# Performance work log

Measured on AMD Instinct MI355X. Metric: run time of the kernel, lower is better.

## Reference

```python
"""Hybrid diffusion / flow-matching trunk: one inference step serving two request groups with shared weights.

Layer i uses token mixer (i mod 3): 0 = differential attention, 1 = bidirectional RWKV-7 time mixing,
2 = windowed grouped-query attention with a per-head sink logit. Every layer is followed by a dense
squared-ReLU MLP. Every sub-layer: pre-RMSNorm, adaLN shift/scale from SiLU(cond) @ ada_w, gated residual.
Context tokens use cond = c_ctx and read only context tokens; latent tokens use cond = c and read
all cached context tokens plus latent tokens (2-D axial rotary on latent q/k only).

Inputs:
  x_prompt   (BATCH, SEQ, D_MODEL)          context tokens of new requests (group i)
  x_sample   (DEC_BATCH, DEC_SEQ, D_MODEL)  noisy latent tokens on a GRID_W-wide grid (group ii)
  cache_da_k / cache_da_v (DEC_BATCH, N_LAYERS_DA, PAST_LEN, DA_HEADS, 2*DA_HEAD_DIM)
  state_rwkv (DEC_BATCH, N_LAYERS_RWKV, 2, RWKV_HEADS, RWKV_HEAD, RWKV_HEAD)   [fwd, bwd] final context states
  cache_swa_k / cache_swa_v (DEC_BATCH, N_LAYERS_SWA, PAST_LEN, SWA_KV_HEADS, SWA_HEAD_DIM)
  c (DEC_BATCH, D_MODEL) conditioning vectors; c_ctx (D_MODEL,) learned context conditioning; weights.
Outputs (tuple):
  y_prompt (BATCH, SEQ, D_MODEL), y_sample (DEC_BATCH, DEC_SEQ, D_MODEL),
  new_da_k, new_da_v (BATCH, N_LAYERS_DA, SEQ, DA_HEADS, 2*DA_HEAD_DIM),
  new_state_rwkv (BATCH, N_LAYERS_RWKV, 2, RWKV_HEADS, RWKV_HEAD, RWKV_HEAD),
  new_swa_k, new_swa_v (BATCH, N_LAYERS_SWA, SEQ, SWA_KV_HEADS, SWA_HEAD_DIM).
"""
import math
import jax, jax.numpy as jnp
from jax import lax

D_MODEL = 1024
BATCH = 32
SEQ = 256
DEPTH = 4
DEC_BATCH = 2
DEC_SEQ = 2048
PAST_LEN = 256

GRID_W = 64
N_MIXERS = 3
N_LAYERS_DA = (DEPTH + 2) // 3
N_LAYERS_RWKV = (DEPTH + 1) // 3
N_LAYERS_SWA = DEPTH // 3
Q_BLOCK = 128
ROPE_BASE = 10000.0
NORM_EPS = 1e-6
D_FF = 4 * D_MODEL
NEG_INF = -1e30
DA_HEAD_DIM = 64
DA_HEADS = D_MODEL // (2 * DA_HEAD_DIM)
RWKV_HEAD = 64
RWKV_HEADS = D_MODEL // RWKV_HEAD
RWKV_DECAY_LORA = 64
RWKV_ICLR_LORA = 64
RWKV_GATE_LORA = 128
RWKV_GN_EPS = 64e-5
SWA_HEAD_DIM = 64
SWA_HEADS = D_MODEL // SWA_HEAD_DIM
SWA_KV_HEADS = SWA_HEADS // 4
SWA_GROUP = SWA_HEADS // SWA_KV_HEADS
WINDOW = 128


f32 = jnp.float32


def rms_norm(x, gain=None):
    xf = x.astype(f32)
    y = xf * lax.rsqrt(jnp.mean(xf * xf, axis=-1, keepdims=True) + NORM_EPS)
    if gain is not None:
        y = y * gain.astype(f32)
    return y.astype(x.dtype)


def modulation(cond, ada_w, ada_b):
    m = jax.nn.silu(cond) @ ada_w + ada_b
    return jnp.split(m[:, None, :], 6, axis=-1)


def adaln(x, shift, scale):
    return rms_norm(x) * (1 + scale) + shift


def squared_relu_mlp(h, w1, w2):
    return jnp.square(jax.nn.relu(h @ w1)) @ w2


def axial_rope(n_tok, head_dim):
    n_rows = n_tok // GRID_W
    rows = jnp.broadcast_to(jnp.arange(n_rows, dtype=f32)[:, None], (n_rows, GRID_W)).reshape(-1)
    cols = jnp.broadcast_to(jnp.arange(GRID_W, dtype=f32)[None, :], (n_rows, GRID_W)).reshape(-1)
    n_freq = head_dim // 4
    inv = ROPE_BASE ** (-jnp.arange(n_freq, dtype=f32) / n_freq)
    ang = jnp.concatenate([rows[:, None] * inv, cols[:, None] * inv], axis=-1)
    return jnp.cos(ang), jnp.sin(ang)


def apply_rope(x, cos, sin):
    shape = (cos.shape[0],) + (1,) * (x.ndim - 3) + (cos.shape[1],)
    cos = cos.reshape(shape)
    sin = sin.reshape(shape)
    x1, x2 = jnp.split(x.astype(f32), 2, axis=-1)
    return jnp.concatenate([x1 * cos - x2 * sin, x2 * cos + x1 * sin], axis=-1).astype(x.dtype)


def map_query_blocks(fn, q):
    b, t = q.shape[:2]
    nb = t // Q_BLOCK
    qb = jnp.moveaxis(q.reshape(b, nb, Q_BLOCK, *q.shape[2:]), 1, 0)
    out = jnp.moveaxis(lax.map(fn, qb), 0, 1)
    return out.reshape(b, t, *out.shape[3:])


def da_project(h, p):
    b, t, _ = h.shape
    q, k, v = jnp.split(h @ p['wqkv'], 3, axis=-1)
    q = rms_norm(q.reshape(b, t, DA_HEADS, 2, DA_HEAD_DIM), p['q_norm'])
    k = rms_norm(k.reshape(b, t, DA_HEADS, 2, DA_HEAD_DIM), p['k_norm'])
    v = v.reshape(b, t, DA_HEADS, 2 * DA_HEAD_DIM)
    return q, k, v


def da_lambda_value(lam, lam_init):
    lp = lam.astype(f32)
    return jnp.exp(jnp.sum(lp[0] * lp[1])) - jnp.exp(jnp.sum(lp[2] * lp[3])) + lam_init


def diff_attention(q, k, v, lam):
    scale = DA_HEAD_DIM ** -0.5

    def block(qb):
        s = jnp.einsum('bqhmd,bshmd->bhmqs', qb, k).astype(f32) * scale
        pr = jax.nn.softmax(s, axis=-1)
        pr = pr[:, :, 0] - lam * pr[:, :, 1]
        return jnp.einsum('bhqs,bshe->bqhe', pr, v).astype(v.dtype)

    return map_query_blocks(block, q)


def da_output(o, p, lam_init):
    b, t = o.shape[:2]
    o = rms_norm(o, p['subln']) * (1.0 - lam_init)
    return o.reshape(b, t, -1) @ p['wo']


def da_context(h, p, lam_init):
    b, t, _ = h.shape
    q, k, v = da_project(h, p)
    lam = da_lambda_value(p['lam'], lam_init)
    o = diff_attention(q, k, v, lam)
    return da_output(o, p, lam_init), k.reshape(b, t, DA_HEADS, 2 * DA_HEAD_DIM), v


def da_latent(h, ctx_k, ctx_v, cos, sin, p, lam_init):
    b = h.shape[0]
    q, k, v = da_project(h, p)
    q = apply_rope(q, cos, sin)
    k = apply_rope(k, cos, sin)
    n_ctx = ctx_k.shape[1]
    keys = jnp.concatenate([ctx_k.reshape(b, n_ctx, DA_HEADS, 2, DA_HEAD_DIM).astype(k.dtype), k], axis=1)
    vals = jnp.concatenate([ctx_v.astype(v.dtype), v], axis=1)
    lam = da_lambda_value(p['lam'], lam_init)
    o = diff_attention(q, keys, vals, lam)
    return da_output(o, p, lam_init)


def swa_project(h, p):
    b, t, _ = h.shape
    nq = SWA_HEADS * SWA_HEAD_DIM
    nk = SWA_KV_HEADS * SWA_HEAD_DIM
    q, k, v = jnp.split(h @ p['wqkv'], [nq, nq + nk], axis=-1)
    q = rms_norm(q.reshape(b, t, SWA_KV_HEADS, SWA_GROUP, SWA_HEAD_DIM), p['q_norm'])
    k = rms_norm(k.reshape(b, t, SWA_KV_HEADS, SWA_HEAD_DIM), p['k_norm'])
    v = v.reshape(b, t, SWA_KV_HEADS, SWA_HEAD_DIM)
    return q, k, v


def swa_context(h, p):
    b, t, _ = h.shape
    q, k, v = swa_project(h, p)
    scale = SWA_HEAD_DIM ** -0.5
    sink = p['sink'].astype(f32).reshape(SWA_KV_HEADS, SWA_GROUP)

    def block(qb):
        s = jnp.einsum('bqjgd,bsjd->bjgqs', qb, k).astype(f32) * scale
        sk = jnp.broadcast_to(sink[None, :, :, None, None], s.shape[:-1] + (1,))
        pr = jax.nn.softmax(jnp.concatenate([s, sk], axis=-1), axis=-1)[..., :-1]
        return jnp.einsum('bjgqs,bsjd->bqjgd', pr, v).astype(v.dtype)

    o = map_query_blocks(block, q)
    return o.reshape(b, t, -1) @ p['wo'], k, v


def swa_latent(h, ctx_k, ctx_v, cos, sin, p):
    b, t, _ = h.shape
    q, k, v = swa_project(h, p)
    q = apply_rope(q, cos, sin)
    k = apply_rope(k, cos, sin)
    scale = SWA_HEAD_DIM ** -0.5
    nb = t // WINDOW
    qb = q.reshape(b, nb, WINDOW, SWA_KV_HEADS, SWA_GROUP, SWA_HEAD_DIM)
    pad = ((0, 0), (WINDOW, WINDOW), (0, 0), (0, 0))
    kp = jnp.pad(k, pad).reshape(b, nb + 2, WINDOW, SWA_KV_HEADS, SWA_HEAD_DIM)
    vp = jnp.pad(v, pad).reshape(b, nb + 2, WINDOW, SWA_KV_HEADS, SWA_HEAD_DIM)
    kband = jnp.concatenate([kp[:, :-2], kp[:, 1:-1], kp[:, 2:]], axis=2)
    vband = jnp.concatenate([vp[:, :-2], vp[:, 1:-1], vp[:, 2:]], axis=2)
    s_loc = jnp.einsum('bnqjgd,bnsjd->bnjgqs', qb, kband).astype(f32) * scale
    qi = jnp.arange(WINDOW)[:, None]
    si = jnp.arange(3 * WINDOW)[None, :]
    rel = si - qi
    in_window = (rel >= 0) & (rel <= 2 * WINDOW)
    key_pos = (jnp.arange(nb)[:, None, None] - 1) * WINDOW + si[None]
    valid = in_window[None] & (key_pos >= 0) & (key_pos < t)
    s_loc = jnp.where(valid[None, :, None, None], s_loc, NEG_INF)
    s_ctx = jnp.einsum('bnqjgd,bljd->bnjgql', qb, ctx_k.astype(q.dtype)).astype(f32) * scale
    sink = p['sink'].astype(f32).reshape(SWA_KV_HEADS, SWA_GROUP)
    sk = jnp.broadcast_to(sink[None, None, :, :, None, None], s_loc.shape[:-1] + (1,))
    n_ctx = ctx_k.shape[1]
    pr = jax.nn.softmax(jnp.concatenate([s_ctx, s_loc, sk], axis=-1), axis=-1)
    o = (jnp.einsum('bnjgql,bljd->bnqjgd', pr[..., :n_ctx], ctx_v.astype(f32))
         + jnp.einsum('bnjgqs,bnsjd->bnqjgd', pr[..., n_ctx:n_ctx + 3 * WINDOW], vband))
    return o.reshape(b, t, -1).astype(h.dtype) @ p['wo']


def token_shift_delta(x):
    xp = jnp.pad(x, ((0, 0), (1, 1), (0, 0)))
    return 0.5 * (xp[:, :-2] + xp[:, 2:]) - x


def wkv_scan(s0, r, w, k, v, a, bb, reverse):
    seq = tuple(jnp.moveaxis(z.astype(f32), 1, 0) for z in (r, w, k, v, a, bb))

    def step(s, inp):
        rt, wt, kt, vt, at, bt = inp
        sa = jnp.einsum('bhvk,bhk->bhv', s, at)
        s = s * wt[:, :, None, :] + sa[..., None] * bt[:, :, None, :] + vt[..., None] * kt[:, :, None, :]
        return s, jnp.einsum('bhvk,bhk->bhv', s, rt)

    s_fin, ys = lax.scan(step, s0.astype(f32), seq, reverse=reverse)
    return s_fin, jnp.moveaxis(ys, 0, 1)


def rwkv_mixer(h, s0, p):
    b, t, d = h.shape
    heads = lambda z: z.reshape(*z.shape[:-1], RWKV_HEADS, RWKV_HEAD)
    xx = token_shift_delta(h)
    xs = h[None] + xx[None] * p['mu'][:, None, None, :]
    r, k, v = jnp.einsum('mbtd,mde->mbte', xs[:3], p['wrkv'])
    xw, xa, xg = xs[3], xs[4], xs[5]
    w_lora = jnp.einsum('zbtr,zrd->zbtd', jnp.tanh(jnp.einsum('btd,zdr->zbtr', xw, p['w1'])), p['w2'])
    w_log = -jax.nn.softplus(-(p['w0'][:, None, None, :] + w_lora).astype(f32)) - 0.5
    decay = jnp.exp(-jnp.exp(w_log))
    a_lora = jnp.einsum('zbtr,zrd->zbtd', jnp.einsum('btd,zdr->zbtr', xa, p['a1']), p['a2'])
    a = jax.nn.sigmoid((p['a0'][:, None, None, :] + a_lora).astype(f32))
    g = jax.nn.sigmoid(xg @ p['g1']) @ p['g2']
    kk = heads((k * p['k_k']).astype(f32))
    kk = kk * lax.rsqrt(jnp.maximum(jnp.sum(kk * kk, axis=-1, keepdims=True), 1e-24))
    kd = heads(k.astype(f32)[None] * (1 + (a - 1) * p['k_a'].astype(f32)))
    b_vec = kk[None] * heads(a)
    r_h = heads(r.astype(f32))
    v_h = heads(v.astype(f32))
    s_f, y_f = wkv_scan(s0[:, 0], r_h, heads(decay[0]), kd[0], v_h, -kk, b_vec[0], False)
    s_b, y_b = wkv_scan(s0[:, 1], r_h, heads(decay[1]), kd[1], v_h, -kk, b_vec[1], True)
    y = y_f + y_b
    mu = jnp.mean(y, axis=-1, keepdims=True)
    var = jnp.mean(jnp.square(y - mu), axis=-1, keepdims=True)
    y = (y - mu) * lax.rsqrt(var + RWKV_GN_EPS) * heads(p['ln_w'].astype(f32)) + heads(p['ln_b'].astype(f32))
    bonus = jnp.sum(r_h[None] * kd * p['r_k'].astype(f32), axis=-1, keepdims=True).sum(axis=0) * v_h
    out = ((y + bonus).reshape(b, t, d).astype(h.dtype) * g) @ p['wo']
    return out, jnp.stack([s_f, s_b], axis=1).astype(h.dtype)


def setup_inputs(seed: int = 0) -> dict:
    key = jax.random.key(seed)
    ks = iter(jax.random.split(key, 64))
    D = D_MODEL

    def nrm(shape, scale):
        return scale * jax.random.normal(next(ks), shape, f32)

    def uni(shape, lo, hi):
        return jax.random.uniform(next(ks), shape, f32, lo, hi)

    nq = SWA_HEADS * SWA_HEAD_DIM
    return {
        'x_prompt': nrm((BATCH, SEQ, D), 1.0),
        'x_sample': nrm((DEC_BATCH, DEC_SEQ, D), 1.0),
        'cache_da_k': nrm((DEC_BATCH, N_LAYERS_DA, PAST_LEN, DA_HEADS, 2 * DA_HEAD_DIM), 1.0),
        'cache_da_v': nrm((DEC_BATCH, N_LAYERS_DA, PAST_LEN, DA_HEADS, 2 * DA_HEAD_DIM), 1.0),
        'state_rwkv': nrm((DEC_BATCH, N_LAYERS_RWKV, 2, RWKV_HEADS, RWKV_HEAD, RWKV_HEAD), 1.0),
        'cache_swa_k': nrm((DEC_BATCH, N_LAYERS_SWA, PAST_LEN, SWA_KV_HEADS, SWA_HEAD_DIM), 1.0),
        'cache_swa_v': nrm((DEC_BATCH, N_LAYERS_SWA, PAST_LEN, SWA_KV_HEADS, SWA_HEAD_DIM), 1.0),
        'c': nrm((DEC_BATCH, D), 1.0),
        'c_ctx': nrm((D,), 1.0),
        'ada_w': nrm((DEPTH, D, 6 * D), 0.5 * D ** -0.5),
        'ada_b': nrm((DEPTH, 6 * D), 0.02),
        'mlp_w1': nrm((DEPTH, D, D_FF), D ** -0.5),
        'mlp_w2': nrm((DEPTH, D_FF, D), D_FF ** -0.5),
        'da_wqkv': nrm((N_LAYERS_DA, D, 3 * D), D ** -0.5),
        'da_q_norm': 1.0 + nrm((N_LAYERS_DA, DA_HEAD_DIM), 0.02),
        'da_k_norm': 1.0 + nrm((N_LAYERS_DA, DA_HEAD_DIM), 0.02),
        'da_lambda': nrm((N_LAYERS_DA, 4, DA_HEAD_DIM), 0.1),
        'da_subln': 1.0 + nrm((N_LAYERS_DA, 2 * DA_HEAD_DIM), 0.02),
        'da_wo': nrm((N_LAYERS_DA, D, D), D ** -0.5),
        'rwkv_mu': uni((N_LAYERS_RWKV, 6, D), 0.0, 1.0),
        'rwkv_wrkv': nrm((N_LAYERS_RWKV, 3, D, D), D ** -0.5),
        'rwkv_w0': uni((N_LAYERS_RWKV, 2, D), -6.0, 1.0),
        'rwkv_w1': nrm((N_LAYERS_RWKV, 2, D, RWKV_DECAY_LORA), D ** -0.5),
        'rwkv_w2': nrm((N_LAYERS_RWKV, 2, RWKV_DECAY_LORA, D), 0.5 * RWKV_DECAY_LORA ** -0.5),
        'rwkv_a0': nrm((N_LAYERS_RWKV, 2, D), 0.1),
        'rwkv_a1': nrm((N_LAYERS_RWKV, 2, D, RWKV_ICLR_LORA), D ** -0.5),
        'rwkv_a2': nrm((N_LAYERS_RWKV, 2, RWKV_ICLR_LORA, D), 0.5 * RWKV_ICLR_LORA ** -0.5),
        'rwkv_g1': nrm((N_LAYERS_RWKV, D, RWKV_GATE_LORA), D ** -0.5),
        'rwkv_g2': nrm((N_LAYERS_RWKV, RWKV_GATE_LORA, D), RWKV_GATE_LORA ** -0.5),
        'rwkv_k_k': 0.85 + nrm((N_LAYERS_RWKV, D), 0.02),
        'rwkv_k_a': 1.0 + nrm((N_LAYERS_RWKV, D), 0.02),
        'rwkv_r_k': nrm((N_LAYERS_RWKV, RWKV_HEADS, RWKV_HEAD), 0.1),
        'rwkv_ln_w': 1.0 + nrm((N_LAYERS_RWKV, D), 0.02),
        'rwkv_ln_b': nrm((N_LAYERS_RWKV, D), 0.02),
        'rwkv_wo': nrm((N_LAYERS_RWKV, D, D), D ** -0.5),
        'swa_wqkv': nrm((N_LAYERS_SWA, D, nq + 2 * SWA_KV_HEADS * SWA_HEAD_DIM), D ** -0.5),
        'swa_q_norm': 1.0 + nrm((N_LAYERS_SWA, SWA_HEAD_DIM), 0.02),
        'swa_k_norm': 1.0 + nrm((N_LAYERS_SWA, SWA_HEAD_DIM), 0.02),
        'swa_sink': nrm((N_LAYERS_SWA, SWA_HEADS), 0.5),
        'swa_wo': nrm((N_LAYERS_SWA, nq, D), nq ** -0.5),
    }


def reference(x_prompt, x_sample, cache_da_k, cache_da_v, state_rwkv, cache_swa_k, cache_swa_v, c,
              c_ctx, ada_w, ada_b, mlp_w1, mlp_w2,
              da_wqkv, da_q_norm, da_k_norm, da_lambda, da_subln, da_wo,
              rwkv_mu, rwkv_wrkv, rwkv_w0, rwkv_w1, rwkv_w2, rwkv_a0, rwkv_a1, rwkv_a2,
              rwkv_g1, rwkv_g2, rwkv_k_k, rwkv_k_a, rwkv_r_k, rwkv_ln_w, rwkv_ln_b, rwkv_wo,
              swa_wqkv, swa_q_norm, swa_k_norm, swa_sink, swa_wo):
    x_ctx = x_prompt
    x_lat = x_sample
    n_lat = x_sample.shape[1]
    cos_da, sin_da = axial_rope(n_lat, DA_HEAD_DIM)
    cos_swa, sin_swa = axial_rope(n_lat, SWA_HEAD_DIM)
    b_ctx = x_prompt.shape[0]
    da_k_list, da_v_list, rwkv_list, swa_k_list, swa_v_list = [], [], [], [], []
    for i in range(DEPTH):
        kind = i % N_MIXERS
        j = i // N_MIXERS
        sh_m_c, sc_m_c, g_m_c, sh_f_c, sc_f_c, g_f_c = modulation(c_ctx[None, :], ada_w[i], ada_b[i])
        sh_m_l, sc_m_l, g_m_l, sh_f_l, sc_f_l, g_f_l = modulation(c, ada_w[i], ada_b[i])
        h_ctx = adaln(x_ctx, sh_m_c, sc_m_c)
        h_lat = adaln(x_lat, sh_m_l, sc_m_l)
        if kind == 0:
            p = {'wqkv': da_wqkv[j], 'q_norm': da_q_norm[j], 'k_norm': da_k_norm[j],
                 'lam': da_lambda[j], 'subln': da_subln[j], 'wo': da_wo[j]}
            lam_init = 0.8 - 0.6 * math.exp(-0.3 * i)
            o_ctx, k_new, v_new = da_context(h_ctx, p, lam_init)
            o_lat = da_latent(h_lat, cache_da_k[:, j], cache_da_v[:, j], cos_da, sin_da, p, lam_init)
            da_k_list.append(k_new)
            da_v_list.append(v_new)
        elif kind == 1:
            p = {'mu': rwkv_mu[j], 'wrkv': rwkv_wrkv[j], 'w0': rwkv_w0[j], 'w1': rwkv_w1[j],
                 'w2': rwkv_w2[j], 'a0': rwkv_a0[j], 'a1': rwkv_a1[j], 'a2': rwkv_a2[j],
                 'g1': rwkv_g1[j], 'g2': rwkv_g2[j], 'k_k': rwkv_k_k[j], 'k_a': rwkv_k_a[j],
                 'r_k': rwkv_r_k[j], 'ln_w': rwkv_ln_w[j], 'ln_b': rwkv_ln_b[j], 'wo': rwkv_wo[j]}
            s_zero = jnp.zeros((b_ctx, 2, RWKV_HEADS, RWKV_HEAD, RWKV_HEAD), f32)
            o_ctx, s_new = rwkv_mixer(h_ctx, s_zero, p)
            o_lat, _ = rwkv_mixer(h_lat, state_rwkv[:, j], p)
            rwkv_list.append(s_new)
        else:
            p = {'wqkv': swa_wqkv[j], 'q_norm': swa_q_norm[j], 'k_norm': swa_k_norm[j],
                 'sink': swa_sink[j], 'wo': swa_wo[j]}
            o_ctx, k_new, v_new = swa_context(h_ctx, p)
            o_lat = swa_latent(h_lat, cache_swa_k[:, j], cache_swa_v[:, j], cos_swa, sin_swa, p)
            swa_k_list.append(k_new)
            swa_v_list.append(v_new)
        x_ctx = x_ctx + g_m_c * o_ctx
        x_lat = x_lat + g_m_l * o_lat
        x_ctx = x_ctx + g_f_c * squared_relu_mlp(adaln(x_ctx, sh_f_c, sc_f_c), mlp_w1[i], mlp_w2[i])
        x_lat = x_lat + g_f_l * squared_relu_mlp(adaln(x_lat, sh_f_l, sc_f_l), mlp_w1[i], mlp_w2[i])
    new_da_k = jnp.stack(da_k_list, axis=1)
    new_da_v = jnp.stack(da_v_list, axis=1)
    new_state_rwkv = jnp.stack(rwkv_list, axis=1)
    new_swa_k = jnp.stack(swa_k_list, axis=1)
    new_swa_v = jnp.stack(swa_v_list, axis=1)
    return (x_ctx, x_lat, new_da_k, new_da_v, new_state_rwkv, new_swa_k, new_swa_v)
```

## Files before the change

### kernel.hip

```cpp
#include <hip/hip_runtime.h>
#include <hip/hip_cooperative_groups.h>
#include <cstdio>
#include <cstdint>
namespace cg = cooperative_groups;
#define DI __device__ __forceinline__
namespace pg8 {
#define PG8_LAS __attribute__((address_space(3)))
typedef unsigned short bf16_t;
typedef short bf16x8 __attribute__((ext_vector_type(8)));
typedef float f32x4 __attribute__((ext_vector_type(4)));
typedef unsigned u32x4 __attribute__((ext_vector_type(4)));
constexpr int BM = 256, BK = 64, HALF = 128, HTB = HALF * BK * 2  , STAGE_BYTES = 8 * HTB, NXCD = 8, WGM = 8;

__host__ __device__ __forceinline__ int lds_byte(int r, int c) { const int st = (r >> 4) * 2 + (c >> 5), rr = r & 15, cc = c & 31, ob = rr * 64 + cc * 2; return st * 1024 + (ob ^ (((ob >> 9) & 1) << 5)); }
__host__ __device__ __forceinline__ void stage_rc(int b, int& R, int& C) { const int st = b / 1024, sb = b % 1024, swz = sb ^ (((sb >> 9) & 1) << 5); R = (st >> 1) * 16 + swz / 64; C = (st & 1) * 32 + (swz % 64) / 2; }
__host__ __device__ __forceinline__ int perm32(int rho) { const int n = rho >> 4, i = rho & 15; return 8 * (i >> 2) + 4 * n + (i & 3); }

struct Unit { int pm, pn; };
struct Gemm { const bf16_t* A; const bf16_t* Bt; int lda, ldb, M, N, K; };

struct StaticOrder {
    int nM, nN, nwg, G, c;
    __host__ __device__ void init(int M, int N, int G_, int c_) { nM = M / BM; nN = N / BM; nwg = nM * nN; G = G_; c = c_; }
    __host__ __device__ bool next(int i, Unit& u) const {
        const long L = (long)i * G + c; if (L >= nwg) return false;
        int wgid = (int)L; { const int q = nwg / NXCD, r = nwg % NXCD, xcd = wgid % NXCD, off = wgid / NXCD; wgid = (xcd < r ? xcd * (q + 1) : r * (q + 1) + (xcd - r) * q) + off; }
        const int nig = WGM * nN, gid = wgid / nig, fm = gid * WGM, gsz = (nM - fm) < WGM ? (nM - fm) : WGM;
        u.pm = fm + ((wgid % nig) % gsz); u.pn = (wgid % nig) / gsz; return true;
    }
    __device__ __forceinline__ void a_ready(const Unit&) const {}
    __device__ __forceinline__ void done(const Unit&) const {}
};


template <class Epi, class Sched, bool ALIGN_EPI = false, bool SP2 = false>
__device__ __forceinline__ void gemm_phase(PG8_LAS unsigned char* lds, const Gemm g, const Sched& S, const Epi& E, const int tid) {
    const int wid = __builtin_amdgcn_readfirstlane(tid >> 6), lane = tid & 63, wr = wid >> 2, wc = wid & 3, fr = lane & 15, fq = lane >> 4;
    const int K = g.K, nt = K / BK;
    unsigned voffA[2], voffB[2];
#pragma unroll
    for (int i = 0; i < 2; ++i) { int R, C; stage_rc(tid * 16 + i * 8192, R, C); const int Rb = Epi::PERM ? ((R & ~31) + perm32(R & 31)) : R;
        voffA[i] = (unsigned)(R * g.lda + C) * 2u; voffB[i] = (unsigned)(Rb * g.ldb + C) * 2u; }
    const size_t kstep = (size_t)(BK * 2);
    const size_t hstepA = (size_t)HALF * g.lda * 2, hstepB = (size_t)HALF * g.ldb * 2;
    const size_t tstepA = 2 * hstepA, tstepB = 2 * hstepB;
    const unsigned ldsw = (unsigned)wid * 1024u;
    const int aoff = lds_byte(wr * 64 + fr, fq * 8), boff = lds_byte(wc * 32 + fr, fq * 8);
#define PG8_SA(b, h) (((b) * 2 + (h)) * HTB)
#define PG8_SB(b, h) ((4 + (b) * 2 + (h)) * HTB)
#define PG8_STAGE(bufoff, gbase, voff) do { _Pragma("unroll") for (int _i = 0; _i < 2; ++_i) \
        __builtin_amdgcn_global_load_lds((const unsigned*)((const char*)(gbase) + (voff)[_i]), (PG8_LAS unsigned*)(lds + (bufoff) + ldsw + _i * 8192), 16, 0, 0); } while (0)
#define PG8_LDA(dst, b, h) do { _Pragma("unroll") for (int m = 0; m < 4; ++m) _Pragma("unroll") for (int k = 0; k < 2; ++k) dst[m][k] = *(const PG8_LAS bf16x8*)(lds + PG8_SA(b, h) + aoff + m * 2048 + k * 1024); } while (0)
#define PG8_LDB(dst, b, h) do { _Pragma("unroll") for (int n = 0; n < 2; ++n) _Pragma("unroll") for (int k = 0; k < 2; ++k) dst[n][k] = *(const PG8_LAS bf16x8*)(lds + PG8_SB(b, h) + boff + n * 2048 + k * 1024); } while (0)
#define PG8_MMA(ai, bj, At, Bt) do { __builtin_amdgcn_s_setprio(1); _Pragma("unroll") for (int m = 0; m < 4; ++m) _Pragma("unroll") for (int n = 0; n < 2; ++n) _Pragma("unroll") for (int k = 0; k < 2; ++k) \
        acc[ai][bj][m][n] = __builtin_amdgcn_mfma_f32_16x16x32_bf16(Bt[n][k], At[m][k], acc[ai][bj][m][n], 0, 0, 0); __builtin_amdgcn_s_setprio(0); } while (0)
#define PG8_WAIT_V(n) asm volatile("s_waitcnt vmcnt(" #n ")" ::: "memory")
#define PG8_WAIT_L(n) asm volatile("s_waitcnt lgkmcnt(" #n ")" ::: "memory")
#define PG8_BAR __builtin_amdgcn_s_barrier()
#define PG8_SCHED __builtin_amdgcn_sched_barrier(0)
    Unit cur, nxt; int ui = 0;
    if (!S.next(0, cur)) return;
    f32x4 acc[2][2][4][2];
#pragma unroll
    for (int a = 0; a < 2; ++a)
#pragma unroll
        for (int b = 0; b < 2; ++b)
#pragma unroll
            for (int m = 0; m < 4; ++m)
#pragma unroll
                for (int n = 0; n < 2; ++n) acc[a][b][m][n] = (f32x4){0.f, 0.f, 0.f, 0.f};
    bf16x8 At[4][2], B0[2][2], B1[2][2];
    const char* cA = (const char*)g.A + (size_t)cur.pm * tstepA; const char* cB = (const char*)g.Bt + (size_t)cur.pn * tstepB;
    S.a_ready(cur);
    if constexpr (SP2) {
        PG8_STAGE(PG8_SB(0, 0), cB, voffB); PG8_STAGE(PG8_SB(0, 1), cB + hstepB, voffB); PG8_STAGE(PG8_SA(0, 0), cA, voffA); PG8_STAGE(PG8_SA(0, 1), cA + hstepA, voffA);
        if (wr == 1) PG8_BAR;
        PG8_WAIT_V(2); PG8_BAR;
        PG8_STAGE(PG8_SB(1, 0), cB + kstep, voffB); PG8_STAGE(PG8_SA(1, 0), cA + kstep, voffA); PG8_STAGE(PG8_SB(1, 1), cB + hstepB + kstep, voffB);
        PG8_WAIT_V(6); PG8_BAR;
    } else {
        PG8_STAGE(PG8_SB(0, 0), cB, voffB); PG8_STAGE(PG8_SA(0, 0), cA, voffA); PG8_STAGE(PG8_SB(0, 1), cB + hstepB, voffB); PG8_STAGE(PG8_SA(0, 1), cA + hstepA, voffA);
        if (wr == 1) PG8_BAR;
        PG8_WAIT_V(4); PG8_BAR;
        PG8_STAGE(PG8_SB(1, 0), cB + kstep, voffB); PG8_STAGE(PG8_SA(1, 0), cA + kstep, voffA); PG8_STAGE(PG8_SB(1, 1), cB + hstepB + kstep, voffB);
        PG8_WAIT_V(6); PG8_BAR;
    }
    for (;;) {
        const bool has_next = S.next(ui + 1, nxt);
        const char* nA = has_next ? (const char*)g.A + (size_t)nxt.pm * tstepA : cA; const char* nB = has_next ? (const char*)g.Bt + (size_t)nxt.pn * tstepB : cB;
        for (int t = 0; t < nt; t += 2) {
            const bool last = (t == nt - 2);
            const char* a1 = cA + (size_t)(t + 1) * kstep;
            const char* a2 = last ? nA : cA + (size_t)(t + 2) * kstep; const char* b2 = last ? nB : cB + (size_t)(t + 2) * kstep;
            const char* a3 = a2 + kstep; const char* b3 = b2 + kstep;
            if (last && has_next) S.a_ready(nxt);
            if constexpr (SP2) {
            PG8_LDB(B0, 0, 0); PG8_LDB(B1, 0, 1); PG8_SCHED; PG8_LDA(At, 0, 0); PG8_STAGE(PG8_SA(1, 1), a1 + hstepA, voffA);
            PG8_WAIT_V(8); PG8_WAIT_L(0); PG8_BAR; PG8_MMA(0, 0, At, B0); PG8_MMA(0, 1, At, B1); PG8_BAR; PG8_SCHED;
            PG8_LDA(At, 0, 1); PG8_STAGE(PG8_SB(0, 0), b2, voffB); PG8_STAGE(PG8_SB(0, 1), b2 + hstepB, voffB); PG8_STAGE(PG8_SA(0, 0), a2, voffA);
            PG8_WAIT_V(8); PG8_WAIT_L(0); PG8_BAR; PG8_MMA(1, 0, At, B0); PG8_MMA(1, 1, At, B1); PG8_BAR; PG8_SCHED;
            PG8_LDB(B0, 1, 0); PG8_LDB(B1, 1, 1); PG8_SCHED; PG8_LDA(At, 1, 0); PG8_STAGE(PG8_SA(0, 1), a2 + hstepA, voffA);
            PG8_WAIT_V(8); PG8_WAIT_L(0); PG8_BAR; PG8_MMA(0, 0, At, B0); PG8_MMA(0, 1, At, B1); PG8_BAR; PG8_SCHED;
            PG8_LDA(At, 1, 1); PG8_STAGE(PG8_SB(1, 0), b3, voffB); PG8_STAGE(PG8_SB(1, 1), b3 + hstepB, voffB); PG8_STAGE(PG8_SA(1, 0), a3, voffA);
            PG8_WAIT_V(8); PG8_WAIT_L(0); PG8_BAR; PG8_MMA(1, 0, At, B0); PG8_MMA(1, 1, At, B1); PG8_BAR; PG8_SCHED;
            } else {
            PG8_LDB(B0, 0, 0); PG8_SCHED; PG8_LDA(At, 0, 0); PG8_STAGE(PG8_SA(1, 1), a1 + hstepA, voffA);
            PG8_WAIT_L(8); PG8_BAR; PG8_WAIT_L(0); PG8_MMA(0, 0, At, B0); PG8_BAR; PG8_SCHED;
            PG8_LDB(B1, 0, 1); PG8_STAGE(PG8_SB(0, 0), b2, voffB);
            PG8_BAR; PG8_WAIT_L(0); PG8_MMA(0, 1, At, B1); PG8_BAR;
            PG8_LDA(At, 0, 1); PG8_STAGE(PG8_SA(0, 0), a2, voffA);
            PG8_BAR; PG8_WAIT_L(0); PG8_MMA(1, 0, At, B0); PG8_BAR; PG8_SCHED;
            PG8_STAGE(PG8_SB(0, 1), b2 + hstepB, voffB);
            PG8_WAIT_V(6); PG8_BAR; PG8_MMA(1, 1, At, B1); PG8_BAR;
            PG8_LDB(B0, 1, 0); PG8_SCHED; PG8_LDA(At, 1, 0); PG8_STAGE(PG8_SA(0, 1), a2 + hstepA, voffA);
            PG8_WAIT_L(8); PG8_BAR; PG8_WAIT_L(0); PG8_MMA(0, 0, At, B0); PG8_BAR; PG8_SCHED;
            PG8_LDB(B1, 1, 1); PG8_STAGE(PG8_SB(1, 0), b3, voffB);
            PG8_BAR; PG8_WAIT_L(0); PG8_MMA(0, 1, At, B1); PG8_BAR;
            PG8_LDA(At, 1, 1); PG8_STAGE(PG8_SA(1, 0), a3, voffA);
            PG8_BAR; PG8_WAIT_L(0); PG8_MMA(1, 0, At, B0); PG8_BAR; PG8_SCHED;
            PG8_STAGE(PG8_SB(1, 1), b3 + hstepB, voffB);
            PG8_WAIT_V(6); PG8_BAR; PG8_MMA(1, 1, At, B1); PG8_BAR;
            }
        }
        if constexpr (ALIGN_EPI) { if (wr == 0) PG8_BAR; }
        if constexpr (!Epi::AFTER_DRAIN) { E(acc, cur, wr, wc, fr, fq); S.done(cur); }
        if (!has_next) break;
#pragma unroll
        for (int a = 0; a < 2; ++a)
#pragma unroll
            for (int b = 0; b < 2; ++b)
#pragma unroll
                for (int m = 0; m < 4; ++m)
#pragma unroll
                    for (int n = 0; n < 2; ++n) acc[a][b][m][n] = (f32x4){0.f, 0.f, 0.f, 0.f};
        cur = nxt; cA = nA; cB = nB; ++ui;
        if constexpr (ALIGN_EPI) { if (wr == 1) PG8_BAR; }
    }
    PG8_WAIT_V(0);
    if constexpr (!ALIGN_EPI) { if (wr == 0) PG8_BAR; }
    PG8_BAR;
    if constexpr (Epi::AFTER_DRAIN) { E.fused(acc, cur, wr, wc, fr, fq, lds, wid, lane); S.done(cur); }
#undef PG8_SA
#undef PG8_SB
#undef PG8_STAGE
#undef PG8_LDA
#undef PG8_LDB
#undef PG8_MMA
#undef PG8_WAIT_V
#undef PG8_WAIT_L
#undef PG8_BAR
#undef PG8_SCHED
}
}


#define LAS __attribute__((address_space(3)))
typedef unsigned short bf16_t;
typedef short bf16x8 __attribute__((ext_vector_type(8)));
typedef float f32x4 __attribute__((ext_vector_type(4)));
typedef float f32x2 __attribute__((ext_vector_type(2)));
typedef float f32x16 __attribute__((ext_vector_type(16)));
typedef unsigned u32x4 __attribute__((ext_vector_type(4)));
typedef unsigned u32x2 __attribute__((ext_vector_type(2)));
typedef __bf16 bf16x2_t __attribute__((ext_vector_type(2)));

constexpr int D = 1024, FFD = 4096, M_CTX = 8192, M_LAT = 4096, M_ALL = 12288, T_CTX = 256, T_LAT = 2048, NPAST = 256;
constexpr int MODW = 6144;
constexpr size_t MiB = 1u << 20;
constexpr size_t O_X = 0, O_DAK = 12582912, O_DAV = 29360128, O_RW = 46137344, O_SWK = 50331648, O_SWV = 52428800;
constexpr size_t WS_MOD = 0;
constexpr size_t WS_BAR = 400 * 1024;
constexpr size_t WS_ROPE = 512 * 1024;
constexpr size_t WS_SEGF = 1 * MiB;
constexpr size_t WS_W = 33 * MiB;
constexpr size_t WS_A = 53 * MiB;
constexpr size_t WS_B = 101 * MiB;
constexpr size_t WS_C = 197 * MiB;
constexpr size_t WS_END = 341 * MiB;
constexpr size_t WS_W1T = WS_A + 24 * MiB, WS_W2T = WS_A + 32 * MiB;
constexpr size_t WS_QKV = WS_B, WS_AO = WS_B + 72 * MiB;
constexpr size_t WS_LORA = WS_B + 72 * MiB;
constexpr size_t WS_RG = WS_A, WS_RAO = WS_A + 24 * MiB, WS_TS = WS_A + 24 * MiB;
constexpr size_t WS_E = WS_C, WS_AA = WS_C + 48 * MiB, WS_Y = WS_C + 96 * MiB;
constexpr size_t WS_VTC = WS_C, WS_VTL = WS_C + 32 * MiB, WS_KC = WS_C + 48 * MiB, WS_KF = WS_C + 64 * MiB;
constexpr size_t WS_S1T = WS_W;
constexpr size_t WS_S2T = WS_W + 14 * MiB;
constexpr size_t WS_G2T = WS_W + 16 * MiB;
constexpr size_t WS_RWO = WS_W + 17 * MiB;
constexpr size_t WS_WQKVT = WS_W, WS_WOT = WS_W + 8 * MiB;

constexpr float LOG2E = 1.4426950408889634f;
constexpr float QSCALE = 0.125f * LOG2E;

struct Params { const float* in[40]; float* out; unsigned char* ws; int ph_lo, ph_hi, repmask, pad; };
typedef const __attribute__((address_space(4))) Params* KP;

DI unsigned cvtpk(float lo, float hi) { f32x2 v = {lo, hi}; bf16x2_t b = __builtin_convertvector(v, bf16x2_t); return __builtin_bit_cast(unsigned, b); }
DI float bflo(unsigned w) { return __uint_as_float(w << 16); }
DI float bfhi(unsigned w) { return __uint_as_float(w & 0xffff0000u); }
DI float bf2f(bf16_t b) { return __uint_as_float(((unsigned)b) << 16); }
DI void unpack8(const u32x4 w, float (&f)[8]) { f[0] = bflo(w.x); f[1] = bfhi(w.x); f[2] = bflo(w.y); f[3] = bfhi(w.y); f[4] = bflo(w.z); f[5] = bfhi(w.z); f[6] = bflo(w.w); f[7] = bfhi(w.w); }
DI u32x4 pack8(const float (&f)[8]) { u32x4 w; w.x = cvtpk(f[0], f[1]); w.y = cvtpk(f[2], f[3]); w.z = cvtpk(f[4], f[5]); w.w = cvtpk(f[6], f[7]); return w; }
template <int CTRL> DI float dpp_mov(float v) { return __uint_as_float((unsigned)__builtin_amdgcn_update_dpp(0, (int)__float_as_uint(v), CTRL, 0xF, 0xF, true)); }
DI float sum2(float v) { v += dpp_mov<0xB1>(v); return v; }
DI float sum8(float v) { v += dpp_mov<0xB1>(v); v += dpp_mov<0x4E>(v); v += dpp_mov<0x141>(v); return v; }
DI float wave_sum(float v) {
#pragma unroll
    for (int o = 1; o < 64; o <<= 1) v += __shfl_xor(v, o);
    return v;
}
DI float sigmoidf_(float x) { return 1.f / (1.f + __expf(-x)); }
DI int cond_of_row(int row) { return row < M_CTX ? 0 : (row < M_CTX + T_LAT ? 1 : 2); }

struct EpiAct {
    static constexpr bool PERM = true, AFTER_DRAIN = false;
    bf16_t* O; int ldc; int mode; bf16_t* O2; int ldc2; const float* b0; const float* b1;
    DI void operator()(const pg8::f32x4 (&acc)[2][2][4][2], const pg8::Unit& u, int wr, int wc, int fr, int fq) const {
        const int row0 = u.pm * 256 + wr * 64 + fr;
        bf16_t* base = O; int ld = ldc; int colt = u.pn * 256; int act0 = 0, act1 = 0; const float* bias = nullptr; float cmul = 1.f;
        if (mode == 1) { act0 = act1 = 1; }
        else if (mode == 2) { if (u.pn >= 12) { base = O2; ld = ldc2; colt = (u.pn - 12) * 256; act0 = (u.pn == 12) ? 2 : 3; act1 = 0; } }
        else if (mode == 3) { act0 = act1 = 4; if (u.pn < 8) { bias = b0 + u.pn * 256; cmul = 0.6065306597126334f; base = O + (size_t)(u.pn >> 2) * M_ALL * D; colt = (u.pn & 3) * 256; }
                              else { bias = b1 + (u.pn - 8) * 256; base = O2 + (size_t)((u.pn - 8) >> 2) * M_ALL * D; colt = (u.pn & 3) * 256; ld = ldc2; } }
        const int cw = wc * 32 + 8 * fq;
#pragma unroll
        for (int ai = 0; ai < 2; ++ai)
#pragma unroll
            for (int m = 0; m < 4; ++m) {
                bf16_t* rowp = base + (size_t)(row0 + ai * 128 + m * 16) * ld + colt + cw;
#pragma unroll
                for (int bj = 0; bj < 2; ++bj) {
                    const int act = bj ? act1 : act0;
                    float v[8];
#pragma unroll
                    for (int j = 0; j < 4; ++j) { v[j] = acc[ai][bj][m][0][j]; v[4 + j] = acc[ai][bj][m][1][j]; }
                    if (act == 1) {
#pragma unroll
                        for (int j = 0; j < 8; ++j) { const float r = fmaxf(v[j], 0.f); v[j] = r * r; }
                    } else if (act == 2) {
#pragma unroll
                        for (int j = 0; j < 8; ++j) { const float e2 = __expf(2.f * v[j]); v[j] = 1.f - 2.f / (e2 + 1.f); }
                    } else if (act == 3) {
#pragma unroll
                        for (int j = 0; j < 8; ++j) v[j] = sigmoidf_(v[j]);
                    } else if (act == 4) {
                        const float* bp = bias + bj * 128 + cw;
#pragma unroll
                        for (int j = 0; j < 8; ++j) v[j] = cmul * sigmoidf_(v[j] + bp[j]);
                    }
                    *(u32x4*)(rowp + bj * 128) = pack8(v);
                }
            }
    }
};
struct EpiRes {
    static constexpr bool PERM = false, AFTER_DRAIN = false;
    float* X; const float* gate3;
    DI void operator()(const pg8::f32x4 (&acc)[2][2][4][2], const pg8::Unit& u, int wr, int wc, int fr, int fq) const {
        const int cond = u.pm < 32 ? 0 : (u.pm < 40 ? 1 : 2);
        const float* g = gate3 + cond * MODW;
        const int col0 = u.pn * 256 + wc * 32 + 4 * fq, row0 = u.pm * 256 + wr * 64 + fr;
#pragma unroll
        for (int bj = 0; bj < 2; ++bj)
#pragma unroll
            for (int n = 0; n < 2; ++n) {
                const int col = col0 + bj * 128 + n * 16;
                const f32x4 gv = *(const f32x4*)(g + col);
#pragma unroll
                for (int ai = 0; ai < 2; ++ai)
#pragma unroll
                    for (int m = 0; m < 4; ++m) {
                        float* p = X + (size_t)(row0 + ai * 128 + m * 16) * D + col;
                        f32x4 v = *(const f32x4*)p; v += gv * acc[ai][bj][m][n]; *(f32x4*)p = v;
                    }
            }
    }
};

template <class Epi> DI void run_gemm(LAS unsigned char* lds, const bf16_t* A, int lda, const bf16_t* Bt, int ldb, int N, int K, const Epi& E, int tid) {
    pg8::Gemm g{A, Bt, lda, ldb, M_ALL, N, K}; pg8::StaticOrder S; S.init(M_ALL, N, (int)gridDim.x, (int)blockIdx.x);
    pg8::gemm_phase<Epi, pg8::StaticOrder, true, true>(lds, g, S, E, tid);
}

DI void titem(const float* W, int N, bf16_t* dst, int ldt, int nrow0, int kcol0, const float* ks, int kb, int nb, LAS float* scr, int lane) {
    const int k0 = 64 * kb, n0 = 32 * nb;
    const int c = lane & 7;
    if (W) {
#pragma unroll 8
        for (int i = 0; i < 32; ++i) { const int kk = 2 * i + (lane >> 5); float w = W[(size_t)(k0 + kk) * N + n0 + (lane & 31)]; if (ks) w *= ks[k0 + kk]; scr[kk * 33 + (lane & 31)] = w; }
        asm volatile("s_waitcnt lgkmcnt(0)" ::: "memory");
#pragma unroll
        for (int j = 0; j < 4; ++j) { const int n = (lane >> 3) + 8 * j; const LAS float* s = scr + (8 * c) * 33 + n;
            u32x4 o; o.x = cvtpk(s[0 * 33], s[1 * 33]); o.y = cvtpk(s[2 * 33], s[3 * 33]); o.z = cvtpk(s[4 * 33], s[5 * 33]); o.w = cvtpk(s[6 * 33], s[7 * 33]);
            *(u32x4*)(dst + (size_t)(nrow0 + n0 + n) * ldt + kcol0 + k0 + 8 * c) = o; }
        asm volatile("s_waitcnt lgkmcnt(0)" ::: "memory");
    } else {
#pragma unroll
        for (int j = 0; j < 4; ++j) { const int n = (lane >> 3) + 8 * j; *(u32x4*)(dst + (size_t)(nrow0 + n0 + n) * ldt + kcol0 + k0 + 8 * c) = (u32x4){0u, 0u, 0u, 0u}; }
    }
}
struct WaveCtx { int gw, ngw, lane; LAS float* scr; };
DI void tmat(const WaveCtx& w, int& itbase, const float* W, int K, int N, bf16_t* dst, int ldt, int nrow0, int kcol0, const float* ks) {
    const int nblk = N / 32, nit = (K / 64) * nblk;
    int first = (w.gw - itbase % w.ngw + w.ngw) % w.ngw;
    for (int it = first; it < nit; it += w.ngw) titem(W, N, dst, ldt, nrow0, kcol0, ks, it / nblk, it % nblk, w.scr, w.lane);
    itbase += nit;
}
DI void tzero(const WaveCtx& w, int& itbase, int K, int N, bf16_t* dst, int ldt, int nrow0, int kcol0) {
    const int nblk = N / 32, nit = (K / 64) * nblk;
    int first = (w.gw - itbase % w.ngw + w.ngw) % w.ngw;
    for (int it = first; it < nit; it += w.ngw) titem(nullptr, N, dst, ldt, nrow0, kcol0, nullptr, it / nblk, it % nblk, w.scr, w.lane);
    itbase += nit;
}

DI void convert_mixer_weights(KP p, const WaveCtx& w, int layer) {
    const int kind = layer % 3, j = layer / 3; unsigned char* ws = p->ws; int ib = 0;
    if (kind == 0) {
        tmat(w, ib, p->in[13] + (size_t)j * D * 3072, D, 3072, (bf16_t*)(ws + WS_WQKVT), D, 0, 0, nullptr);
        tmat(w, ib, p->in[18] + (size_t)j * D * D, D, D, (bf16_t*)(ws + WS_WOT), D, 0, 0, nullptr);
    } else if (kind == 2) {
        tmat(w, ib, p->in[35], D, 1536, (bf16_t*)(ws + WS_WQKVT), D, 0, 0, nullptr);
        tmat(w, ib, p->in[39], D, D, (bf16_t*)(ws + WS_WOT), D, 0, 0, nullptr);
    } else {
        bf16_t* s1 = (bf16_t*)(ws + WS_S1T); const float* mu = p->in[19];
        for (int m = 0; m < 3; ++m) {
            tmat(w, ib, p->in[20] + (size_t)m * D * D, D, D, s1, 2048, m * 1024, 0, nullptr);
            tmat(w, ib, p->in[20] + (size_t)m * D * D, D, D, s1, 2048, m * 1024, 1024, mu + m * D);
        }
        for (int d = 0; d < 2; ++d) {
            tmat(w, ib, p->in[22] + (size_t)d * D * 64, D, 64, s1, 2048, 3072 + d * 64, 0, nullptr);
            tmat(w, ib, p->in[22] + (size_t)d * D * 64, D, 64, s1, 2048, 3072 + d * 64, 1024, mu + 3 * D);
            tmat(w, ib, p->in[25] + (size_t)d * D * 64, D, 64, s1, 2048, 3200 + d * 64, 0, nullptr);
            tmat(w, ib, p->in[25] + (size_t)d * D * 64, D, 64, s1, 2048, 3200 + d * 64, 1024, mu + 4 * D);
        }
        tmat(w, ib, p->in[27], D, 128, s1, 2048, 3328, 0, nullptr);
        tmat(w, ib, p->in[27], D, 128, s1, 2048, 3328, 1024, mu + 5 * D);
        tzero(w, ib, 2048, 128, s1, 2048, 3456, 0);
        bf16_t* s2 = (bf16_t*)(ws + WS_S2T);
        for (int rg = 0; rg < 4; ++rg)
            for (int kb = 0; kb < 4; ++kb) {
                if (kb == rg) tmat(w, ib, (rg < 2 ? p->in[23] : p->in[26]) + (size_t)(rg & 1) * 64 * D, 64, D, s2, 256, rg * 1024, kb * 64, nullptr);
                else tzero(w, ib, 64, D, s2, 256, rg * 1024, kb * 64);
            }
        bf16_t* g2 = (bf16_t*)(ws + WS_G2T);
        tmat(w, ib, p->in[28], 128, D, g2, 256, 0, 0, nullptr);
        tzero(w, ib, 128, D, g2, 256, 0, 128);
        tmat(w, ib, p->in[34], D, D, (bf16_t*)(ws + WS_RWO), D, 0, 0, nullptr);
    }
}
DI void convert_mlp_weights(KP p, const WaveCtx& w, int layer) {
    int ib = 0;
    tmat(w, ib, p->in[11] + (size_t)layer * D * FFD, D, FFD, (bf16_t*)(p->ws + WS_W1T), D, 0, 0, nullptr);
    tmat(w, ib, p->in[12] + (size_t)layer * D * FFD, FFD, D, (bf16_t*)(p->ws + WS_W2T), FFD, 0, 0, nullptr);
}

DI void phase_mod(KP p, LAS unsigned char* lds, const int tid) {
    LAS float* sl = (LAS float*)lds;
    LAS float* red = sl + 3 * 1024;
    for (int i = tid; i < 3 * 1024; i += 512) { const int c = i >> 10, k = i & 1023; const float v = (c == 0) ? p->in[8][k] : p->in[7][(c - 1) * 1024 + k]; sl[i] = v / (1.f + __expf(-v)); }
    __syncthreads();
    float* mod = (float*)(p->ws + WS_MOD);
    const int cg_ = tid & 63, kg = tid >> 6;
    for (int unit = blockIdx.x; unit < 4 * 96; unit += gridDim.x) {
        const int l = unit / 96, c0 = (unit % 96) * 64;
        const float* W = p->in[9] + (size_t)l * D * MODW + c0 + cg_;
        float a0 = 0.f, a1 = 0.f, a2 = 0.f;
#pragma unroll 8
        for (int k = kg * 128; k < kg * 128 + 128; ++k) { const float wv = W[(size_t)k * MODW]; a0 += sl[k] * wv; a1 += sl[1024 + k] * wv; a2 += sl[2048 + k] * wv; }
        red[(kg * 3 + 0) * 64 + cg_] = a0; red[(kg * 3 + 1) * 64 + cg_] = a1; red[(kg * 3 + 2) * 64 + cg_] = a2;
        __syncthreads();
        if (tid < 192) { const int c = tid >> 6; float s = p->in[10][l * MODW + c0 + cg_];
#pragma unroll
            for (int q = 0; q < 8; ++q) s += red[(q * 3 + c) * 64 + cg_];
            mod[(size_t)(l * 3 + c) * MODW + c0 + cg_] = s; }
        __syncthreads();
    }
    float* rc = (float*)(p->ws + WS_ROPE); float* rs = rc + 2048 * 32;
    for (int i = blockIdx.x * 512 + tid; i < 2048 * 32; i += gridDim.x * 512) {
        const int t = i >> 5, jj = i & 31; const int pos = (jj < 16) ? (t >> 6) : (t & 63); const int f = jj & 15;
        const float inv = __builtin_amdgcn_exp2f(-(float)f * (13.287712379549449f / 16.f)); const float ang = (float)pos * inv;
        const float kq = rintf(ang * 0.15915494309189535f); float rr = fmaf(-kq, 6.2831855f, ang); rr = fmaf(-kq, -1.7484555e-7f, rr);
        rc[i] = __cosf(rr); rs[i] = __sinf(rr);
    }
}

DI void norm_row(const float* xr, const float* sc, const float* sh, int lane, f32x4 (&h)[4], bool valid) {
    const f32x4* x4 = (const f32x4*)xr + lane; float ss = 0.f;
#pragma unroll
    for (int j = 0; j < 4; ++j) { h[j] = valid ? x4[64 * j] : (f32x4){0.f, 0.f, 0.f, 0.f}; ss += (h[j].x * h[j].x + h[j].y * h[j].y) + (h[j].z * h[j].z + h[j].w * h[j].w); }
    const float rstd = rsqrtf(wave_sum(ss) * (1.f / D) + 1e-6f);
    const f32x4* sc4 = (const f32x4*)sc + lane; const f32x4* sh4 = (const f32x4*)sh + lane;
#pragma unroll
    for (int j = 0; j < 4; ++j) { const f32x4 s = sc4[64 * j], b = sh4[64 * j]; h[j] = valid ? (h[j] * rstd * (1.f + s) + b) : (f32x4){0.f, 0.f, 0.f, 0.f}; }
}
DI const float* xrow_ptr(KP p, int row, bool from_input) {
    if (from_input) return row < M_CTX ? p->in[0] + (size_t)row * D : p->in[1] + (size_t)(row - M_CTX) * D;
    return p->out + O_X + (size_t)row * D;
}
DI void phase_norm(KP p, const WaveCtx& w, int layer, int which) {
    const float* mod = (const float*)(p->ws + WS_MOD) + (size_t)layer * 3 * MODW;
    bf16_t* H = (bf16_t*)(p->ws + WS_A);
    const bool from_in = (layer == 0 && which == 0);
    for (int row = w.gw; row < M_ALL; row += w.ngw) {
        const float* mc = mod + cond_of_row(row) * MODW + which * 3 * D;
        const float* xr = xrow_ptr(p, row, from_in);
        f32x4 h[4];
        if (from_in) { const f32x4* x4 = (const f32x4*)xr + w.lane; f32x4* o4 = (f32x4*)(p->out + O_X + (size_t)row * D) + w.lane;
#pragma unroll
            for (int j = 0; j < 4; ++j) o4[64 * j] = x4[64 * j]; }
        norm_row(xr, mc + D, mc, w.lane, h, true);
        u32x2* o = (u32x2*)(H + (size_t)row * D) + w.lane;
#pragma unroll
        for (int j = 0; j < 4; ++j) { u32x2 v; v.x = cvtpk(h[j].x, h[j].y); v.y = cvtpk(h[j].z, h[j].w); o[64 * j] = v; }
    }
}
DI void phase_norm_rwkv(KP p, const WaveCtx& w, int layer) {
    const float* mod = (const float*)(p->ws + WS_MOD) + (size_t)layer * 3 * MODW;
    bf16_t* A2 = (bf16_t*)(p->ws + WS_A);
    for (int row = w.gw; row < M_ALL; row += w.ngw) {
        const float* mc = mod + cond_of_row(row) * MODW;
        int t, T; if (row < M_CTX) { t = row & 255; T = T_CTX; } else { t = (row - M_CTX) & 2047; T = T_LAT; }
        const float* xr = p->out + O_X + (size_t)row * D;
        f32x4 hc[4], hp[4], hn[4];
        norm_row(xr, mc + D, mc, w.lane, hc, true);
        norm_row(xr - D, mc + D, mc, w.lane, hp, t > 0);
        norm_row(t < T - 1 ? xr + D : xr, mc + D, mc, w.lane, hn, t < T - 1);
        u32x2* o = (u32x2*)(A2 + (size_t)row * 2048) + w.lane;
#pragma unroll
        for (int j = 0; j < 4; ++j) {
            u32x2 v; v.x = cvtpk(hc[j].x, hc[j].y); v.y = cvtpk(hc[j].z, hc[j].w); o[64 * j] = v;
            const f32x4 xx = 0.5f * (hp[j] + hn[j]) - hc[j];
            u32x2 q; q.x = cvtpk(xx.x, xx.y); q.y = cvtpk(xx.z, xx.w); o[256 + 64 * j] = q;
        }
    }
}

struct AttnCfg {
    int ldq;
    int nq, nk;
    int vw;
    int dv, nvh;
    int kl, j;
    const float *qn, *kn;
    float *kout, *vout;
    const float *ck, *cv;
};
DI AttnCfg make_cfg(KP p, int kind, int j) {
    AttnCfg c;
    if (kind == 0) { c.ldq = 3072; c.nq = 16; c.nk = 16; c.vw = 1024; c.dv = 128; c.nvh = 8; c.kl = 2; c.j = j; c.qn = p->in[14] + j * 64; c.kn = p->in[15] + j * 64;
        c.kout = p->out + O_DAK; c.vout = p->out + O_DAV; c.ck = p->in[2]; c.cv = p->in[3]; }
    else { c.ldq = 1536; c.nq = 16; c.nk = 4; c.vw = 256; c.dv = 64; c.nvh = 4; c.kl = 1; c.j = 0; c.qn = p->in[36]; c.kn = p->in[37];
        c.kout = p->out + O_SWK; c.vout = p->out + O_SWV; c.ck = p->in[5]; c.cv = p->in[6]; }
    return c;
}

DI void phase_qkprep(KP p, const WaveCtx& w, const AttnCfg& c, LAS unsigned char* lds_wave) {
    bf16_t* QKV = (bf16_t*)(p->ws + WS_QKV); bf16_t* Kf = (bf16_t*)(p->ws + WS_KF);
    const float* rc = (const float*)(p->ws + WS_ROPE); const float* rs = rc + 2048 * 32;
    const int lane = w.lane, g = lane >> 1, half = lane & 1;
    const int ng = c.nq + c.nk;
    for (int row = w.gw; row < M_ALL; row += w.ngw) {
        const bool lat = row >= M_CTX; const int tl = lat ? ((row - M_CTX) & 2047) : 0;
        const int b = row >> 8, t = row & 255;
        if (g < ng) {
            const bool isq = g < c.nq;
            const int col = (isq ? g * 64 : 1024 + (g - c.nq) * 64) + half * 32;
            bf16_t* src = QKV + (size_t)row * c.ldq + col;
            float v[32]; float ss = 0.f;
#pragma unroll
            for (int q4 = 0; q4 < 4; ++q4) { const u32x4 wv = *(const u32x4*)(src + 8 * q4); float f[8]; unpack8(wv, f);
#pragma unroll
                for (int e = 0; e < 8; ++e) { v[8 * q4 + e] = f[e]; ss += f[e] * f[e]; } }
            ss = sum2(ss);
            const float rstd = rsqrtf(ss * (1.f / 64.f) + 1e-6f);
            const float* gn = (isq ? c.qn : c.kn) + half * 32;
#pragma unroll
            for (int e = 0; e < 32; ++e) v[e] = v[e] * rstd * gn[e];
            if (lat) {
                const float* cp = rc + tl * 32; const float* sp = rs + tl * 32;
#pragma unroll
                for (int e = 0; e < 32; ++e) { const float pr = dpp_mov<0xB1>(v[e]); const float cs = cp[e], sn = sp[e]; v[e] = half ? (v[e] * cs + pr * sn) : (v[e] * cs - pr * sn); }
            }
            if (!isq && !lat) {
                float* ko = c.kout + ((size_t)(b * c.kl + c.j) * 256 + t) * (c.nk * 64) + (g - c.nq) * 64 + half * 32;
#pragma unroll
                for (int q4 = 0; q4 < 8; ++q4) *(f32x4*)(ko + 4 * q4) = (f32x4){v[4 * q4], v[4 * q4 + 1], v[4 * q4 + 2], v[4 * q4 + 3]};
            }
            if (isq) {
#pragma unroll
                for (int q4 = 0; q4 < 4; ++q4) { float f[8];
#pragma unroll
                    for (int e = 0; e < 8; ++e) f[e] = v[8 * q4 + e] * QSCALE;
                    *(u32x4*)(src + 8 * q4) = pack8(f); }
            } else {
                bf16_t* kd = Kf + ((size_t)(row >> 5) * c.nk + (g - c.nq)) * 2048 + (row & 31) * 8;
#pragma unroll
                for (int q4 = 0; q4 < 4; ++q4) { float f[8];
#pragma unroll
                    for (int e = 0; e < 8; ++e) f[e] = v[8 * q4 + e];
                    *(u32x4*)(kd + (half * 2 + (q4 >> 1)) * 512 + (q4 & 1) * 256) = pack8(f); }
            }
        }
        if (!lat) {
            const bf16_t* vs = QKV + (size_t)row * c.ldq + 1024 + c.nk * 64;
            float* vo = c.vout + ((size_t)(b * c.kl + c.j) * 256 + t) * c.vw;
            for (int i = lane * 4; i < c.vw; i += 256) { const u32x2 wv = *(const u32x2*)(vs + i); *(f32x4*)(vo + i) = (f32x4){bflo(wv.x), bfhi(wv.x), bflo(wv.y), bfhi(wv.y)}; }
        }
    }
    {
        const int kw = c.nk * 64; bf16_t* Kc = (bf16_t*)(p->ws + WS_KC);
        const int n8 = 2 * 256 * kw / 8;
        for (int i = w.gw * 64 + lane; i < n8; i += w.ngw * 64) {
            const int r = (i * 8) / kw, cc = (i * 8) % kw; const int b = r >> 8, t = r & 255;
            const float* s = c.ck + ((size_t)(b * c.kl + c.j) * 256 + t) * kw + cc;
            const f32x4 a = *(const f32x4*)s, bq = *(const f32x4*)(s + 4);
            u32x4 o; o.x = cvtpk(a.x, a.y); o.y = cvtpk(a.z, a.w); o.z = cvtpk(bq.x, bq.y); o.w = cvtpk(bq.z, bq.w);
            const int gk = cc >> 6, cl = cc & 63;
            *(u32x4*)(Kc + ((size_t)(r >> 5) * c.nk + gk) * 2048 + (cl >> 4) * 512 + ((cl >> 3) & 1) * 256 + (r & 31) * 8) = o;
        }
    }
    {
        LAS bf16_t* T = (LAS bf16_t*)lds_wave; const int pitch = c.dv + 2;
        bf16_t* VtC = (bf16_t*)(p->ws + WS_VTC); bf16_t* VtL = (bf16_t*)(p->ws + WS_VTL);
        const int n_ctx = 32 * 8 * c.nvh, n_lat = 2 * 64 * c.nvh, n_cache = 2 * 8 * c.nvh, ntile = n_ctx + n_lat + n_cache;
        const int cpr = c.dv / 8;
        for (int tile = w.gw; tile < ntile; tile += w.ngw) {
            int vh, blk, seq, kindt; int r = tile;
            if (r < n_ctx) { kindt = 0; vh = r % c.nvh; r /= c.nvh; blk = r % 8; seq = r / 8; }
            else if (r < n_ctx + n_lat) { r -= n_ctx; kindt = 1; vh = r % c.nvh; r /= c.nvh; blk = r % 64; seq = r / 64; }
            else { r -= n_ctx + n_lat; kindt = 2; vh = r % c.nvh; r /= c.nvh; blk = r % 8; seq = r / 8; }
            for (int ch = lane; ch < 32 * cpr; ch += 64) {
                const int tr = ch / cpr, cc = (ch % cpr) * 8; u32x4 wv;
                if (kindt == 2) { const float* s = c.cv + ((size_t)(seq * c.kl + c.j) * 256 + blk * 32 + tr) * c.vw + vh * c.dv + cc;
                    const f32x4 a = *(const f32x4*)s, bq = *(const f32x4*)(s + 4); wv.x = cvtpk(a.x, a.y); wv.y = cvtpk(a.z, a.w); wv.z = cvtpk(bq.x, bq.y); wv.w = cvtpk(bq.z, bq.w); }
                else { const int row = (kindt == 0 ? seq * 256 : M_CTX + seq * 2048) + blk * 32 + tr;
                    wv = *(const u32x4*)(QKV + (size_t)row * c.ldq + 1024 + c.nk * 64 + vh * c.dv + cc); }
                LAS unsigned* d = (LAS unsigned*)(T + tr * pitch + cc);
                d[0] = wv.x; d[1] = wv.y; d[2] = wv.z; d[3] = wv.w;
            }
            asm volatile("s_waitcnt lgkmcnt(0)" ::: "memory");
            bf16_t* dst;
            if (kindt == 0) dst = VtC + (size_t)((seq * c.nvh + vh) * c.dv) * 256 + (size_t)blk * 32 * c.dv;
            else dst = VtL + (size_t)((seq * c.nvh + vh) * c.dv) * 2304 + (size_t)((kindt == 1 ? 8 : 0) + blk) * 32 * c.dv;
            for (int id = lane; id < c.dv * 4; id += 64) {
                const int r = id & 31, hi = (id >> 5) & 1, sl = (id >> 6) & 1, d = (id >> 7) * 32 + r;
                unsigned short e[8];
#pragma unroll
                for (int q = 0; q < 8; ++q) { const int kv = 16 * sl + 8 * (q >> 2) + 4 * hi + (q & 3); e[q] = T[kv * pitch + d]; }
                u32x4 o; o.x = e[0] | ((unsigned)e[1] << 16); o.y = e[2] | ((unsigned)e[3] << 16); o.z = e[4] | ((unsigned)e[5] << 16); o.w = e[6] | ((unsigned)e[7] << 16);
                *(u32x4*)(dst + (size_t)id * 8) = o;
            }
            asm volatile("s_waitcnt lgkmcnt(0)" ::: "memory");
        }
    }
}

#define MFMA32(a, b, c) __builtin_amdgcn_mfma_f32_32x32x16_bf16((a), (b), (c), 0, 0, 0)
DI int crow(int r, int hi) { return (r & 3) + 8 * (r >> 2) + 4 * hi; }

template <int NDT, bool MASK>
DI void attn_seg(f32x16 (&o)[NDT], float& m, float& l, const bf16x8 (&qr)[4], const bf16_t* K, int kts, const bf16_t* Vt, int ntiles, int lane, int hi, int qpos, int kpos0) {
    const bf16_t* kp = K + lane * 8;
    const bf16_t* vp = Vt + lane * 8;
    bf16x8 kf[4];
#pragma unroll
    for (int d0 = 0; d0 < 4; ++d0) kf[d0] = *(const bf16x8*)(kp + 512 * d0);
    for (int t = 0; t < ntiles; ++t) {
        bf16x8 vf[NDT][2];
#pragma unroll
        for (int dt = 0; dt < NDT; ++dt) { vf[dt][0] = *(const bf16x8*)(vp + (size_t)(t * NDT + dt) * 1024); vf[dt][1] = *(const bf16x8*)(vp + (size_t)(t * NDT + dt) * 1024 + 512); }
        f32x16 pr;
#pragma unroll
        for (int r = 0; r < 16; ++r) pr[r] = 0.f;
#pragma unroll
        for (int d0 = 0; d0 < 4; ++d0) pr = MFMA32(kf[d0], qr[d0], pr);
        if (t + 1 < ntiles) {
            const bf16_t* kn = kp + (size_t)(t + 1) * kts;
#pragma unroll
            for (int d0 = 0; d0 < 4; ++d0) kf[d0] = *(const bf16x8*)(kn + 512 * d0);
        }
        if (MASK) {
#pragma unroll
            for (int r = 0; r < 16; ++r) { const int dl = kpos0 + t * 32 + crow(r, hi) - qpos; if (dl > 128 || dl < -128) pr[r] = -1e30f; }
        }
        float mx = fmaxf(fmaxf(pr[0], pr[1]), fmaxf(pr[2], pr[3]));
#pragma unroll
        for (int r = 4; r < 16; r += 4) mx = fmaxf(mx, fmaxf(fmaxf(pr[r], pr[r + 1]), fmaxf(pr[r + 2], pr[r + 3])));
        mx = fmaxf(mx, __shfl_xor(mx, 32));
        if (__builtin_amdgcn_ballot_w64(mx > m) != 0ull) {
            const float mn = fmaxf(m, mx);
            const float alpha = __builtin_amdgcn_exp2f(m - mn);
            m = mn; l *= alpha;
#pragma unroll
            for (int dt = 0; dt < NDT; ++dt)
#pragma unroll
                for (int r = 0; r < 16; ++r) o[dt][r] *= alpha;
        }
        float rsum = 0.f;
#pragma unroll
        for (int r = 0; r < 16; ++r) { pr[r] = __builtin_amdgcn_exp2f(pr[r] - m); rsum += pr[r]; }
        l += rsum;
        bf16x8 pb[2];
#pragma unroll
        for (int s = 0; s < 2; ++s) { u32x4 wv; wv.x = cvtpk(pr[8 * s], pr[8 * s + 1]); wv.y = cvtpk(pr[8 * s + 2], pr[8 * s + 3]); wv.z = cvtpk(pr[8 * s + 4], pr[8 * s + 5]); wv.w = cvtpk(pr[8 * s + 6], pr[8 * s + 7]); pb[s] = __builtin_bit_cast(bf16x8, wv); }
#pragma unroll
        for (int dt = 0; dt < NDT; ++dt) {
            o[dt] = MFMA32(vf[dt][0], pb[0], o[dt]); o[dt] = MFMA32(vf[dt][1], pb[1], o[dt]);
        }
    }
}
DI void load_q(bf16x8 (&qr)[4], const bf16_t* Q, int ldq, int r32, int hi) {
#pragma unroll
    for (int d0 = 0; d0 < 4; ++d0) qr[d0] = *(const bf16x8*)(Q + (size_t)r32 * ldq + 16 * d0 + 8 * hi);
}
template <int NDT> DI void zero_o(f32x16 (&o)[NDT]) {
#pragma unroll
    for (int dt = 0; dt < NDT; ++dt)
#pragma unroll
        for (int r = 0; r < 16; ++r) o[dt][r] = 0.f;
}

DI void da_unit(KP p, int layer, bool is_lat, int b, int h, int qb, int lane, float lam, float lam_init, LAS float* osm, int mpsel) {
    const int j = layer / 3;
    const bf16_t* QKV = (const bf16_t*)(p->ws + WS_QKV); const bf16_t* Kc = (const bf16_t*)(p->ws + WS_KC); const bf16_t* Kf = (const bf16_t*)(p->ws + WS_KF);
    const bf16_t* VtC = (const bf16_t*)(p->ws + WS_VTC); const bf16_t* VtL = (const bf16_t*)(p->ws + WS_VTL);
    bf16_t* AO = (bf16_t*)(p->ws + WS_AO);
    const int row0 = (is_lat ? M_CTX + b * 2048 : b * 256) + qb * 32;
    const int seq0 = is_lat ? M_CTX + b * 2048 : b * 256;
    f32x16 o2[4];
    const int mp_lo = mpsel < 0 ? 0 : mpsel, mp_hi = mpsel < 0 ? 2 : mpsel + 1;
#pragma unroll 1
    for (int mp = mp_lo; mp < mp_hi; ++mp) {
        int r32 = lane & 31, hi = lane >> 5; asm volatile("" : "+v"(r32), "+v"(hi));
        bf16x8 qr[4]; load_q(qr, QKV + (size_t)row0 * 3072 + h * 128 + mp * 64, 3072, r32, hi);
        float m = -1e30f, l = 0.f; zero_o<4>(o2);
        const int gsel = h * 2 + mp;
        if (is_lat) {
            const bf16_t* vt = VtL + (size_t)((b * 8 + h) * 128) * 2304;
            attn_seg<4, false>(o2, m, l, qr, Kc + ((size_t)(b * 8) * 16 + gsel) * 2048, 16 * 2048, vt, 8, lane, hi, 0, 0);
            attn_seg<4, false>(o2, m, l, qr, Kf + ((size_t)(seq0 >> 5) * 16 + gsel) * 2048, 16 * 2048, vt + 8 * 4096, 64, lane, hi, 0, 0);
        } else {
            attn_seg<4, false>(o2, m, l, qr, Kf + ((size_t)(seq0 >> 5) * 16 + gsel) * 2048, 16 * 2048, VtC + (size_t)((b * 8 + h) * 128) * 256, 8, lane, hi, 0, 0);
        }
        l += __shfl_xor(l, 32);
        const float il = 1.f / l;
        if (mpsel < 0) {
            if (mp == 0) {
#pragma unroll
                for (int dt = 0; dt < 4; ++dt)
#pragma unroll
                    for (int r = 0; r < 16; ++r) osm[(dt * 16 + r) * 64 + lane] = o2[dt][r] * il;
            } else {
#pragma unroll
                for (int dt = 0; dt < 4; ++dt)
#pragma unroll
                    for (int r = 0; r < 16; ++r) o2[dt][r] = osm[(dt * 16 + r) * 64 + lane] - lam * o2[dt][r] * il;
            }
        } else {
#pragma unroll
            for (int dt = 0; dt < 4; ++dt)
#pragma unroll
                for (int r = 0; r < 16; ++r) o2[dt][r] *= il;
        }
    }
    if (mpsel == 1) {
#pragma unroll
        for (int dt = 0; dt < 4; ++dt)
#pragma unroll
            for (int r = 0; r < 16; ++r) osm[(dt * 16 + r) * 64 + lane] = o2[dt][r];
    }
    if (mpsel >= 0) {
        asm volatile("s_waitcnt lgkmcnt(0)\n\ts_barrier" ::: "memory");
        if (mpsel == 1) return;
#pragma unroll
        for (int dt = 0; dt < 4; ++dt)
#pragma unroll
            for (int r = 0; r < 16; ++r) o2[dt][r] -= lam * osm[(dt * 16 + r) * 64 + lane];
    }
    f32x16 (&o1)[4] = o2;
    int r32 = lane & 31, hi = lane >> 5; asm volatile("" : "+v"(r32), "+v"(hi));
    float ss = 0.f;
#pragma unroll
    for (int dt = 0; dt < 4; ++dt)
#pragma unroll
        for (int r = 0; r < 16; ++r) ss += o1[dt][r] * o1[dt][r];
    ss += __shfl_xor(ss, 32);
    const float sc = rsqrtf(ss * (1.f / 128.f) + 1e-6f) * (1.f - lam_init);
    const float* sg = p->in[17] + j * 128;
    bf16_t* orow = AO + (size_t)(row0 + r32) * D + h * 128;
#pragma unroll
    for (int dt = 0; dt < 4; ++dt)
#pragma unroll
        for (int k4 = 0; k4 < 4; ++k4) {
            const int d = dt * 32 + 8 * k4 + 4 * hi; const f32x4 gq = *(const f32x4*)(sg + d);
            u32x2 wv; wv.x = cvtpk(o1[dt][4 * k4] * sc * gq.x, o1[dt][4 * k4 + 1] * sc * gq.y); wv.y = cvtpk(o1[dt][4 * k4 + 2] * sc * gq.z, o1[dt][4 * k4 + 3] * sc * gq.w);
            *(u32x2*)(orow + d) = wv;
        }
}
DI void phase_attn_da(KP p, int layer, int wave, int lane, LAS float* osm) {
    const int j = layer / 3;
    const float* lp = p->in[16] + j * 256;
    const float s1 = wave_sum(lp[lane] * lp[64 + lane]), s2 = wave_sum(lp[128 + lane] * lp[192 + lane]);
    const float lam_init = 0.8f - 0.6f * expf(-0.3f * (float)layer);
    const float lam = expf(s1) - expf(s2) + lam_init;
    const int G = gridDim.x;
    if (G == 256) {
        const int x = blockIdx.x & 7, slot = blockIdx.x >> 3;
        {
            const int idx = slot * 4 + (wave & 3); const int bh = 2 * x + (idx >> 6), qb = idx & 63;
            da_unit(p, layer, true, bh >> 3, bh & 7, qb, lane, lam, lam_init, osm - (wave >> 2) * 4 * 4096, wave >> 2);
        }
        { const int bh = x * 32 + slot; da_unit(p, layer, false, bh >> 3, bh & 7, wave, lane, lam, lam_init, osm, -1); }
    } else {
        if (wave < 4) { for (int u = blockIdx.x * 4 + wave; u < 1024; u += G * 4) { const int qb = u & 63, bh = u >> 6; da_unit(p, layer, true, bh >> 3, bh & 7, qb, lane, lam, lam_init, osm, -1); } }
        else { for (int u = blockIdx.x * 4 + (wave - 4); u < 2048; u += G * 4) { const int bh = u >> 3, qb = u & 7; da_unit(p, layer, false, bh >> 3, bh & 7, qb, lane, lam, lam_init, osm, -1); } }
    }
}

DI void swa_unit(KP p, bool is_lat, int b, int qh, int qb, int lane) {
    const bf16_t* QKV = (const bf16_t*)(p->ws + WS_QKV); const bf16_t* Kc = (const bf16_t*)(p->ws + WS_KC); const bf16_t* Kf = (const bf16_t*)(p->ws + WS_KF);
    const bf16_t* VtC = (const bf16_t*)(p->ws + WS_VTC); const bf16_t* VtL = (const bf16_t*)(p->ws + WS_VTL);
    bf16_t* AO = (bf16_t*)(p->ws + WS_AO);
    int r32 = lane & 31, hi = lane >> 5; asm volatile("" : "+v"(r32), "+v"(hi));
    const int kvh = qh >> 2;
    const int seq0 = is_lat ? M_CTX + b * 2048 : b * 256;
    const int row0 = seq0 + qb * 32;
    bf16x8 qr[4]; load_q(qr, QKV + (size_t)row0 * 1536 + qh * 64, 1536, r32, hi);
    f32x16 o[2]; zero_o<2>(o); float m = -1e30f, l = 0.f;
    if (is_lat) {
        const bf16_t* vt = VtL + (size_t)((b * 4 + kvh) * 64) * 2304;
        attn_seg<2, false>(o, m, l, qr, Kc + ((size_t)(b * 8) * 4 + kvh) * 2048, 4 * 2048, vt, 8, lane, hi, 0, 0);
        const int q0 = qb * 32; int t0 = q0 - 128; if (t0 < 0) t0 = 0; int t1 = q0 + 160; if (t1 > 2048) t1 = 2048;
        attn_seg<2, true>(o, m, l, qr, Kf + ((size_t)((seq0 + t0) >> 5) * 4 + kvh) * 2048, 4 * 2048, vt + (size_t)(8 + (t0 >> 5)) * 2048, (t1 - t0) >> 5, lane, hi, q0 + r32, t0);
    } else {
        attn_seg<2, false>(o, m, l, qr, Kf + ((size_t)(seq0 >> 5) * 4 + kvh) * 2048, 4 * 2048, VtC + (size_t)((b * 4 + kvh) * 64) * 256, 8, lane, hi, 0, 0);
    }
    l += __shfl_xor(l, 32);
    l += __builtin_amdgcn_exp2f(p->in[38][qh] * LOG2E - m);
    const float il = 1.f / l;
    bf16_t* orow = AO + (size_t)(row0 + r32) * D + qh * 64;
#pragma unroll
    for (int dt = 0; dt < 2; ++dt)
#pragma unroll
        for (int k4 = 0; k4 < 4; ++k4) {
            const int d = dt * 32 + 8 * k4 + 4 * hi;
            u32x2 wv; wv.x = cvtpk(o[dt][4 * k4] * il, o[dt][4 * k4 + 1] * il); wv.y = cvtpk(o[dt][4 * k4 + 2] * il, o[dt][4 * k4 + 3] * il);
            *(u32x2*)(orow + d) = wv;
        }
}
DI void phase_attn_swa(KP p, int wave, int lane) {
    const int G = gridDim.x;
    if (G == 256) {
        const int x = blockIdx.x & 7, slot = blockIdx.x >> 3;
        { const int idx = slot * 8 + wave; const int qh = (x & 3) * 4 + (idx >> 6), qb = idx & 63; swa_unit(p, true, x >> 2, qh, qb, lane); }
        for (int it = 0; it < 2; ++it) { const int pair = x * 64 + slot * 2 + it; swa_unit(p, false, pair >> 4, pair & 15, wave, lane); }
    } else {
        for (int u = blockIdx.x * 8 + wave; u < 2048; u += G * 8) { const int qb = u & 63, bq = u >> 6; swa_unit(p, true, bq >> 4, bq & 15, qb, lane); }
        for (int u = blockIdx.x * 8 + wave; u < 4096; u += G * 8) { const int qb = u & 7, bq = u >> 3; swa_unit(p, false, bq >> 4, bq & 15, qb, lane); }
    }
}

struct ScanRun {
    int row0;
    int h, dir;
    int t_first;
    int nsteps;
    int kind;
    const float* init;
    int init_ident;
    bf16_t* yout;
    float* fin;
};
DI void scan_run(KP p, const ScanRun& R, LAS float* sm, int lane) {
    const bf16_t* RKV = (const bf16_t*)(p->ws + WS_B);
    const bf16_t* E = (const bf16_t*)(p->ws + WS_E) + (size_t)R.dir * M_ALL * D;
    const bf16_t* AA = (const bf16_t*)(p->ws + WS_AA) + (size_t)R.dir * M_ALL * D;
    const int rg = lane >> 3, ks = lane & 7;
    const int st = lane >> 3, cs = lane & 7;
    const int hc = R.h * 64 + cs * 8;
    float kkw[8], kaw[8];
#pragma unroll
    for (int e = 0; e < 8; ++e) { kkw[e] = p->in[29][hc + e]; kaw[e] = p->in[30][hc + e]; }
    f32x2 s[8][4];
#pragma unroll
    for (int i = 0; i < 8; ++i)
#pragma unroll
        for (int q = 0; q < 4; ++q) {
            f32x2 v = {0.f, 0.f};
            if (R.init) v = *(const f32x2*)(R.init + (8 * rg + i) * 64 + 8 * ks + 2 * q);
            else if (R.init_ident) { v.x = (8 * rg + i == 8 * ks + 2 * q) ? 1.f : 0.f; v.y = (8 * rg + i == 8 * ks + 2 * q + 1) ? 1.f : 0.f; }
            s[i][q] = v;
        }
    const int sgn = R.dir ? -1 : 1;
    const int nch = R.nsteps >> 3;
    u32x4 gr, gk, gv, ge, ga;
    auto issue = [&](int c) {
        const int t = R.t_first + sgn * (c * 8 + st);
        const size_t row = (size_t)(R.row0 + t);
        gr = *(const u32x4*)(RKV + row * 3072 + hc); gk = *(const u32x4*)(RKV + row * 3072 + 1024 + hc); gv = *(const u32x4*)(RKV + row * 3072 + 2048 + hc);
        ge = *(const u32x4*)(E + row * D + hc); ga = *(const u32x4*)(AA + row * D + hc);
    };
    issue(0);
    for (int c = 0; c < nch; ++c) {
        {
            float fr[8], fk[8], fv[8], fe[8], fa[8];
            unpack8(gr, fr); unpack8(gk, fk); unpack8(gv, fv); unpack8(ge, fe); unpack8(ga, fa);
            float ss = 0.f; float kk[8];
#pragma unroll
            for (int e = 0; e < 8; ++e) { kk[e] = fk[e] * kkw[e]; ss += kk[e] * kk[e]; }
            ss = sum8(ss);
            const float rn = rsqrtf(fmaxf(ss, 1e-24f));
            LAS float* d = sm + st * 384 + cs * 8;
            f32x4 o0, o1;
#pragma unroll
            for (int e = 0; e < 8; ++e) kk[e] *= rn;
            o0 = (f32x4){-kk[0], -kk[1], -kk[2], -kk[3]}; o1 = (f32x4){-kk[4], -kk[5], -kk[6], -kk[7]}; *(LAS f32x4*)(d) = o0; *(LAS f32x4*)(d + 4) = o1;
            float wv[8];
#pragma unroll
            for (int e = 0; e < 8; ++e) wv[e] = __expf(-fe[e]);
            o0 = (f32x4){wv[0], wv[1], wv[2], wv[3]}; o1 = (f32x4){wv[4], wv[5], wv[6], wv[7]}; *(LAS f32x4*)(d + 64) = o0; *(LAS f32x4*)(d + 68) = o1;
            o0 = (f32x4){kk[0] * fa[0], kk[1] * fa[1], kk[2] * fa[2], kk[3] * fa[3]}; o1 = (f32x4){kk[4] * fa[4], kk[5] * fa[5], kk[6] * fa[6], kk[7] * fa[7]}; *(LAS f32x4*)(d + 128) = o0; *(LAS f32x4*)(d + 132) = o1;
            float kd[8];
#pragma unroll
            for (int e = 0; e < 8; ++e) kd[e] = fk[e] * (1.f + (fa[e] - 1.f) * kaw[e]);
            o0 = (f32x4){kd[0], kd[1], kd[2], kd[3]}; o1 = (f32x4){kd[4], kd[5], kd[6], kd[7]}; *(LAS f32x4*)(d + 192) = o0; *(LAS f32x4*)(d + 196) = o1;
            o0 = (f32x4){fr[0], fr[1], fr[2], fr[3]}; o1 = (f32x4){fr[4], fr[5], fr[6], fr[7]}; *(LAS f32x4*)(d + 256) = o0; *(LAS f32x4*)(d + 260) = o1;
            if (R.kind == 1) { o0 = (f32x4){0.f, 0.f, 0.f, 0.f}; o1 = o0; } else { o0 = (f32x4){fv[0], fv[1], fv[2], fv[3]}; o1 = (f32x4){fv[4], fv[5], fv[6], fv[7]}; }
            *(LAS f32x4*)(d + 320) = o0; *(LAS f32x4*)(d + 324) = o1;
        }
        if (c + 1 < nch) issue(c + 1);
        asm volatile("s_waitcnt lgkmcnt(0)" ::: "memory");
#pragma unroll 2
        for (int q8 = 0; q8 < 8; ++q8) {
            const LAS float* b = sm + q8 * 384;
            f32x2 A[4], W[4], Bv[4], KD[4], Rr[4]; float V[8];
            { const f32x4 x0 = *(const LAS f32x4*)(b + 8 * ks), x1 = *(const LAS f32x4*)(b + 8 * ks + 4); A[0] = (f32x2){x0.x, x0.y}; A[1] = (f32x2){x0.z, x0.w}; A[2] = (f32x2){x1.x, x1.y}; A[3] = (f32x2){x1.z, x1.w}; }
            { const f32x4 x0 = *(const LAS f32x4*)(b + 64 + 8 * ks), x1 = *(const LAS f32x4*)(b + 64 + 8 * ks + 4); W[0] = (f32x2){x0.x, x0.y}; W[1] = (f32x2){x0.z, x0.w}; W[2] = (f32x2){x1.x, x1.y}; W[3] = (f32x2){x1.z, x1.w}; }
            { const f32x4 x0 = *(const LAS f32x4*)(b + 128 + 8 * ks), x1 = *(const LAS f32x4*)(b + 128 + 8 * ks + 4); Bv[0] = (f32x2){x0.x, x0.y}; Bv[1] = (f32x2){x0.z, x0.w}; Bv[2] = (f32x2){x1.x, x1.y}; Bv[3] = (f32x2){x1.z, x1.w}; }
            { const f32x4 x0 = *(const LAS f32x4*)(b + 192 + 8 * ks), x1 = *(const LAS f32x4*)(b + 192 + 8 * ks + 4); KD[0] = (f32x2){x0.x, x0.y}; KD[1] = (f32x2){x0.z, x0.w}; KD[2] = (f32x2){x1.x, x1.y}; KD[3] = (f32x2){x1.z, x1.w}; }
            { const f32x4 x0 = *(const LAS f32x4*)(b + 256 + 8 * ks), x1 = *(const LAS f32x4*)(b + 256 + 8 * ks + 4); Rr[0] = (f32x2){x0.x, x0.y}; Rr[1] = (f32x2){x0.z, x0.w}; Rr[2] = (f32x2){x1.x, x1.y}; Rr[3] = (f32x2){x1.z, x1.w}; }
            { const f32x4 x0 = *(const LAS f32x4*)(b + 320 + 8 * rg), x1 = *(const LAS f32x4*)(b + 320 + 8 * rg + 4); V[0] = x0.x; V[1] = x0.y; V[2] = x0.z; V[3] = x0.w; V[4] = x1.x; V[5] = x1.y; V[6] = x1.z; V[7] = x1.w; }
            float sa[8];
#pragma unroll
            for (int i = 0; i < 8; ++i) { f32x2 a2 = s[i][0] * A[0]; a2 += s[i][1] * A[1]; a2 += s[i][2] * A[2]; a2 += s[i][3] * A[3]; sa[i] = a2.x + a2.y; }
#pragma unroll
            for (int i = 0; i < 8; ++i) sa[i] = sum8(sa[i]);
            float y[8];
#pragma unroll
            for (int i = 0; i < 8; ++i) {
                const f32x2 sa2 = {sa[i], sa[i]}, v2 = {V[i], V[i]};
                f32x2 y2 = {0.f, 0.f};
#pragma unroll
                for (int q = 0; q < 4; ++q) { f32x2 tq = s[i][q] * W[q]; tq += sa2 * Bv[q]; tq += v2 * KD[q]; s[i][q] = tq; y2 += tq * Rr[q]; }
                y[i] = y2.x + y2.y;
            }
            if (R.yout) {
#pragma unroll
                for (int i = 0; i < 8; ++i) y[i] = sum8(y[i]);
                if (ks == 0) {
                    const int t = R.t_first + sgn * (c * 8 + q8);
                    *(u32x4*)(R.yout + (size_t)(R.row0 + t) * D + R.h * 64 + 8 * rg) = pack8(y);
                }
            }
        }
        asm volatile("s_waitcnt lgkmcnt(0)" ::: "memory");
    }
    if (R.fin) {
#pragma unroll
        for (int i = 0; i < 8; ++i) {
            float* fp = R.fin + (8 * rg + i) * 64 + 8 * ks;
            *(f32x4*)(fp) = (f32x4){s[i][0].x, s[i][0].y, s[i][1].x, s[i][1].y}; *(f32x4*)(fp + 4) = (f32x4){s[i][2].x, s[i][2].y, s[i][3].x, s[i][3].y};
        }
    }
}
constexpr int LSEG = 128, NSEG = 16;
DI void lat_scan_ids(int scan, int& b, int& h, int& dir) { b = scan >> 5; h = (scan >> 1) & 15; dir = scan & 1; }
DI void phase_scan1(KP p, LAS float* sm, int wave, int lane) {
    const int gw = blockIdx.x * 8 + wave;
    bf16_t* Y = (bf16_t*)(p->ws + WS_Y); float* SEGF = (float*)(p->ws + WS_SEGF);
    for (int slot = gw; slot < 2048; slot += gridDim.x * 8) {
        if (slot < 1024) {
            const int b = slot >> 5, h = (slot >> 1) & 15, dir = slot & 1;
            ScanRun R; R.row0 = b * 256; R.h = h; R.dir = dir; R.t_first = dir ? 255 : 0; R.nsteps = 256; R.kind = 0; R.init = nullptr; R.init_ident = 0;
            R.yout = Y + (size_t)dir * M_ALL * D; R.fin = p->out + O_RW + (size_t)((b * 2 + dir) * 16 + h) * 4096;
            scan_run(p, R, sm, lane);
        } else {
            for (int sub = 0; sub < 2; ++sub) {
                const int q = (slot - 1024) * 2 + sub; if (q >= 1984) break;
                int scan, seg, kind;
                if (q < 1024) { scan = q >> 4; seg = q & 15; kind = 0; } else { const int q2 = q - 1024; scan = q2 / 15; seg = 1 + q2 % 15; kind = 1; }
                int b, h, dir; lat_scan_ids(scan, b, h, dir);
                ScanRun R; R.row0 = M_CTX + b * 2048; R.h = h; R.dir = dir; R.t_first = dir ? (2047 - LSEG * seg) : LSEG * seg; R.nsteps = LSEG; R.kind = kind;
                R.init = (kind == 0 && seg == 0) ? p->in[4] + (size_t)((b * 2 + dir) * 16 + h) * 4096 : nullptr; R.init_ident = kind;
                R.yout = (kind == 0 && seg == 0) ? Y + (size_t)dir * M_ALL * D : nullptr;
                R.fin = SEGF + ((size_t)(scan * NSEG + seg) * 2 + kind) * 4096;
                scan_run(p, R, sm, lane);
            }
        }
    }
}
DI void phase_combine(KP p, LAS float* sm, const int tid) {
    const float* SEGF = (const float*)(p->ws + WS_SEGF); float* TS = (float*)(p->ws + WS_TS);
    LAS float* smT = sm; LAS float* smP = sm + 4096;
    for (int scan = blockIdx.x; scan < 64; scan += gridDim.x) {
        const int i = tid >> 3, c0 = (tid & 7) * 8;
        float cur[8];
        { const float* L0 = SEGF + ((size_t)(scan * NSEG + 0) * 2 + 0) * 4096 + tid * 8;
#pragma unroll
          for (int e = 0; e < 8; ++e) cur[e] = L0[e]; }
        f32x4 pn0, pn1, ln0, ln1;
        { const float* Pk = SEGF + ((size_t)(scan * NSEG + 1) * 2 + 1) * 4096 + tid * 8; pn0 = *(const f32x4*)Pk; pn1 = *(const f32x4*)(Pk + 4);
          const float* Lk = SEGF + ((size_t)(scan * NSEG + 1) * 2 + 0) * 4096 + tid * 8; ln0 = *(const f32x4*)Lk; ln1 = *(const f32x4*)(Lk + 4); }
        for (int k = 1; k < NSEG; ++k) {
            float* Tk = TS + (size_t)(scan * NSEG + k) * 4096 + tid * 8;
            *(f32x4*)Tk = (f32x4){cur[0], cur[1], cur[2], cur[3]}; *(f32x4*)(Tk + 4) = (f32x4){cur[4], cur[5], cur[6], cur[7]};
            if (k == NSEG - 1) break;
            *(LAS f32x4*)(smT + tid * 8) = (f32x4){cur[0], cur[1], cur[2], cur[3]}; *(LAS f32x4*)(smT + tid * 8 + 4) = (f32x4){cur[4], cur[5], cur[6], cur[7]};
            *(LAS f32x4*)(smP + tid * 8) = pn0; *(LAS f32x4*)(smP + tid * 8 + 4) = pn1;
            float acc[8] = {ln0.x, ln0.y, ln0.z, ln0.w, ln1.x, ln1.y, ln1.z, ln1.w};
            if (k + 1 < NSEG - 1) {
                const float* Pk = SEGF + ((size_t)(scan * NSEG + k + 1) * 2 + 1) * 4096 + tid * 8; pn0 = *(const f32x4*)Pk; pn1 = *(const f32x4*)(Pk + 4);
                const float* Lk = SEGF + ((size_t)(scan * NSEG + k + 1) * 2 + 0) * 4096 + tid * 8; ln0 = *(const f32x4*)Lk; ln1 = *(const f32x4*)(Lk + 4);
            }
            asm volatile("s_waitcnt lgkmcnt(0)\n\ts_barrier" ::: "memory");
#pragma unroll 8
            for (int j = 0; j < 64; ++j) { const float tv = smT[i * 64 + j]; const f32x4 p0 = *(const LAS f32x4*)(smP + j * 64 + c0), p1 = *(const LAS f32x4*)(smP + j * 64 + c0 + 4);
                acc[0] += tv * p0.x; acc[1] += tv * p0.y; acc[2] += tv * p0.z; acc[3] += tv * p0.w; acc[4] += tv * p1.x; acc[5] += tv * p1.y; acc[6] += tv * p1.z; acc[7] += tv * p1.w; }
#pragma unroll
            for (int e = 0; e < 8; ++e) cur[e] = acc[e];
            asm volatile("s_waitcnt lgkmcnt(0)\n\ts_barrier" ::: "memory");
        }
        asm volatile("s_waitcnt lgkmcnt(0)\n\ts_barrier" ::: "memory");
    }
}
DI void phase_scan2(KP p, LAS float* sm, int wave, int lane) {
    bf16_t* Y = (bf16_t*)(p->ws + WS_Y); const float* TS = (const float*)(p->ws + WS_TS);
    if (wave >= 4) return;
    for (int q2 = blockIdx.x * 4 + wave; q2 < 960; q2 += gridDim.x * 4) {
        const int scan = q2 / 15, seg = 1 + q2 % 15; int b, h, dir; lat_scan_ids(scan, b, h, dir);
        ScanRun R; R.row0 = M_CTX + b * 2048; R.h = h; R.dir = dir; R.t_first = dir ? (2047 - LSEG * seg) : LSEG * seg; R.nsteps = LSEG; R.kind = 0;
        R.init = TS + (size_t)(scan * NSEG + seg) * 4096; R.init_ident = 0; R.yout = Y + (size_t)dir * M_ALL * D; R.fin = nullptr;
        scan_run(p, R, sm, lane);
    }
}
DI void phase_rwkv_post(KP p, const WaveCtx& w) {
    const bf16_t* RKV = (const bf16_t*)(p->ws + WS_B); const bf16_t* AA = (const bf16_t*)(p->ws + WS_AA); const bf16_t* Y = (const bf16_t*)(p->ws + WS_Y);
    const bf16_t* Gt = (const bf16_t*)(p->ws + WS_RG); bf16_t* AO = (bf16_t*)(p->ws + WS_RAO);
    for (int u = w.gw; u < M_ALL * 2; u += w.ngw) {
        const int row = u >> 1, c0 = (u & 1) * 512 + w.lane * 8;
        float yf[8], yb[8], r[8], k[8], v[8], a0[8], a1[8], g[8];
        unpack8(*(const u32x4*)(Y + (size_t)row * D + c0), yf); unpack8(*(const u32x4*)(Y + (size_t)(M_ALL + row) * D + c0), yb);
        unpack8(*(const u32x4*)(RKV + (size_t)row * 3072 + c0), r); unpack8(*(const u32x4*)(RKV + (size_t)row * 3072 + 1024 + c0), k); unpack8(*(const u32x4*)(RKV + (size_t)row * 3072 + 2048 + c0), v);
        unpack8(*(const u32x4*)(AA + (size_t)row * D + c0), a0); unpack8(*(const u32x4*)(AA + (size_t)(M_ALL + row) * D + c0), a1);
        unpack8(*(const u32x4*)(Gt + (size_t)row * D + c0), g);
        float y[8], sy = 0.f, bo = 0.f;
#pragma unroll
        for (int e = 0; e < 8; ++e) { y[e] = yf[e] + yb[e]; sy += y[e];
            const float ka = p->in[30][c0 + e]; bo += r[e] * p->in[31][c0 + e] * k[e] * (2.f + (a0[e] + a1[e] - 2.f) * ka); }
        const float mu = sum8(sy) * (1.f / 64.f); bo = sum8(bo);
        float sv = 0.f;
#pragma unroll
        for (int e = 0; e < 8; ++e) { y[e] -= mu; sv += y[e] * y[e]; }
        const float rstd = rsqrtf(sum8(sv) * (1.f / 64.f) + 64e-5f);
        float o[8];
#pragma unroll
        for (int e = 0; e < 8; ++e) o[e] = (y[e] * rstd * p->in[32][c0 + e] + p->in[33][c0 + e] + bo * v[e]) * g[e];
        *(u32x4*)(AO + (size_t)row * D + c0) = pack8(o);
    }
}

#define GAS __attribute__((address_space(1)))
#define XB_TMO      128
#define XB_XCNT(j)  (256  + 64 * (j))
#define XB_XSUB(j)  (1280 + 64 * (j))
#define XB_XGEN(j)  (2304 + 64 * (j))
#define XB_TOP      3328
#define XB_TOPGEN   3392
#define XCD_BAR_WORDS 3456
#define XB_SPIN_CAP (1u << 18)

__device__ __forceinline__ unsigned xb_ld(unsigned* p)              { return __hip_atomic_load(p, __ATOMIC_RELAXED, __HIP_MEMORY_SCOPE_AGENT); }
__device__ __forceinline__ unsigned xb_add(unsigned* p, unsigned v) { return __hip_atomic_fetch_add(p, v, __ATOMIC_RELAXED, __HIP_MEMORY_SCOPE_AGENT); }
__device__ __forceinline__ unsigned xb_xcc_id() { return (unsigned)__builtin_amdgcn_s_getreg((3 << 11) | 20) & 0xFu; }
#define XB_SPIN(cond, bar) do { unsigned _sp = 0; while (cond) { __builtin_amdgcn_s_sleep(1); \
    if ((++_sp & 255u) == 0u) { if (xb_ld(&(bar)[XB_TMO])) break; if (_sp > XB_SPIN_CAP) { atomicAdd(&(bar)[XB_TMO], 1u); break; } } } } while (0)

struct XcdBarrier {
    unsigned* bar; unsigned x;
    volatile LAS unsigned* st;
};

__device__ __forceinline__ XcdBarrier xcd_barrier_post(unsigned* bar, volatile LAS unsigned* st) {
    XcdBarrier b; b.bar = bar; b.x = xb_xcc_id(); b.st = st;
    if (threadIdx.x == 0) (void)xb_add(&bar[XB_XCNT(b.x)], 1u);
    return b;
}
__device__ __forceinline__ void xcd_barrier_complete(unsigned* bar, unsigned x, unsigned& nloc, unsigned& nx) {
    const unsigned G = gridDim.x * gridDim.y * gridDim.z;
    unsigned sum, cnt, mine, sp = 0u;
    for (;;) {
        sum = 0u; cnt = 0u; mine = 0u;
#pragma unroll
        for (unsigned j = 0; j < 16; ++j) { const unsigned c = xb_ld(&bar[XB_XCNT(j)]); sum += c; cnt += (c > 0u) ? 1u : 0u; mine = (j == x) ? c : mine; }
        if (sum == G) break;
        __builtin_amdgcn_s_sleep(1);
        if ((++sp & 255u) == 0u) { if (xb_ld(&bar[XB_TMO])) break; if (sp > XB_SPIN_CAP) { atomicAdd(&bar[XB_TMO], 1u); break; } }
    }
    nloc = mine > 0u ? mine : 1u; nx = cnt > 0u ? cnt : 1u;
}

__device__ __forceinline__ void xcd_barrier(const XcdBarrier& b) {
    asm volatile("s_waitcnt vmcnt(0)" ::: "memory");
    __syncthreads();
    if (threadIdx.x == 0) {
        unsigned* bar = b.bar;
        __builtin_amdgcn_s_waitcnt(0);
        unsigned nloc = b.st[0], nx = b.st[1];
        if (nloc == 0u) { xcd_barrier_complete(bar, b.x, nloc, nx); b.st[0] = nloc; b.st[1] = nx; }
        const unsigned old = xb_add(&bar[XB_XSUB(b.x)], 1u);
        const unsigned gen = old / nloc;
        if (old + 1u == (gen + 1u) * nloc) {
            __builtin_amdgcn_fence(__ATOMIC_RELEASE, "agent");
            asm volatile("s_waitcnt vmcnt(0)" ::: "memory");
            const unsigned og = xb_add(&bar[XB_TOP], 1u);
            const unsigned tg = og / nx;
            if (og + 1u == (tg + 1u) * nx) xb_add(&bar[XB_TOPGEN], 1u);
            else XB_SPIN(xb_ld(&bar[XB_TOPGEN]) == tg, bar);
            __builtin_amdgcn_fence(__ATOMIC_ACQUIRE, "agent");
            xb_add(&bar[XB_XGEN(b.x)], 1u);
            asm volatile("s_waitcnt vmcnt(0)" ::: "memory");
        } else {
            XB_SPIN(xb_ld(&bar[XB_XGEN(b.x)]) == gen, bar);
            __builtin_amdgcn_fence(__ATOMIC_ACQUIRE, "agent");
            asm volatile("s_waitcnt vmcnt(0)" ::: "memory");
        }
    }
    __syncthreads();
}


constexpr int LDS_BYTES = 147456;
constexpr int NPHASES = 37;
constexpr int LDS_BST = 139264;

#ifndef REPMASK
#define REPMASK 0
#endif
#ifndef N_LAUNCH_MODE
#define N_LAUNCH_MODE 1
#endif
enum Op { OP_P0 = 0, OP_NORM, OP_GEMM_QKV, OP_QKPREP, OP_ATTN, OP_GEMM_WO, OP_NORM_R, OP_GEMM_S1, OP_GEMM_S2A, OP_GEMM_S2B, OP_SCAN1, OP_COMBINE, OP_SCAN2, OP_POST, OP_NORM_MLP, OP_GEMM_UP, OP_GEMM_DOWN };
#ifndef PHMASK
#define PHMASK 0xFFFFFFFFu
#endif
__host__ __device__ inline void decode_phase(int pc, int& layer, int& op) {
    if (pc == 0) { layer = 0; op = OP_P0; return; }
    int r = pc - 1;
    if (r < 8) layer = 0; else if (r < 20) { layer = 1; r -= 8; } else if (r < 28) { layer = 2; r -= 20; } else { layer = 3; r -= 28; }
    if (layer != 1) { op = (r < 5) ? (OP_NORM + r) : (OP_NORM_MLP + (r - 5)); }
    else { op = (r < 8) ? (OP_NORM_R + r) : (r == 8 ? OP_GEMM_WO : OP_NORM_MLP + (r - 9)); }
}
DI void run_op(KP p, int layer, int op, LAS unsigned char* lds, const int tid) {
        const int lane = tid & 63, wave = __builtin_amdgcn_readfirstlane(tid >> 6);
        WaveCtx w; w.gw = blockIdx.x * 8 + wave; w.ngw = gridDim.x * 8; w.lane = lane; w.scr = (LAS float*)(lds + wave * 16384);
        const int kind = layer % 3, j = layer / 3;
        const float* modl = (const float*)(p->ws + WS_MOD) + (size_t)layer * 3 * MODW;
        int gk = 0;
        const bf16_t* gA = nullptr; const bf16_t* gB = nullptr; int lda = 0, ldb = 0, gN = 0, gK = 0;
        EpiAct EA{nullptr, 0, 0, nullptr, 0, nullptr, nullptr}; EpiRes ER{p->out + O_X, nullptr};
        if (!((PHMASK >> op) & 1u)) op = -1;
        switch (op) {
        case OP_P0: phase_mod(p, lds, tid); convert_mixer_weights(p, w, 0); break;
        case OP_NORM: if (layer > 0) convert_mixer_weights(p, w, layer); phase_norm(p, w, layer, 0); break;
        case OP_GEMM_QKV: { const int ldq = kind == 0 ? 3072 : 1536; gk = 1; gA = (const bf16_t*)(p->ws + WS_A); lda = D; gB = (const bf16_t*)(p->ws + WS_WQKVT); ldb = D; gN = ldq; gK = D;
            EA.O = (bf16_t*)(p->ws + WS_QKV); EA.ldc = ldq; EA.mode = 0; } break;
        case OP_QKPREP: { const AttnCfg cfg = make_cfg(p, kind, j); phase_qkprep(p, w, cfg, lds + wave * 16384); } break;
        case OP_ATTN: if (kind == 0) phase_attn_da(p, layer, wave, lane, (LAS float*)(lds + wave * 16384)); else phase_attn_swa(p, wave, lane); break;
        case OP_GEMM_WO: gk = 2; gA = (const bf16_t*)(p->ws + (kind == 1 ? WS_RAO : WS_AO)); lda = D; gB = (const bf16_t*)(p->ws + (kind == 1 ? WS_RWO : WS_WOT)); ldb = D; gN = D; gK = D; ER.gate3 = modl + 2 * D; break;
        case OP_NORM_R: convert_mixer_weights(p, w, layer); phase_norm_rwkv(p, w, layer); break;
        case OP_GEMM_S1: gk = 1; gA = (const bf16_t*)(p->ws + WS_A); lda = 2048; gB = (const bf16_t*)(p->ws + WS_S1T); ldb = 2048; gN = 3584; gK = 2048;
            EA.O = (bf16_t*)(p->ws + WS_B); EA.ldc = 3072; EA.mode = 2; EA.O2 = (bf16_t*)(p->ws + WS_LORA); EA.ldc2 = 512; break;
        case OP_GEMM_S2A: gk = 1; gA = (const bf16_t*)(p->ws + WS_LORA); lda = 512; gB = (const bf16_t*)(p->ws + WS_S2T); ldb = 256; gN = 4096; gK = 256;
            EA.O = (bf16_t*)(p->ws + WS_E); EA.ldc = D; EA.mode = 3; EA.O2 = (bf16_t*)(p->ws + WS_AA); EA.ldc2 = D; EA.b0 = p->in[21]; EA.b1 = p->in[24]; break;
        case OP_GEMM_S2B: gk = 1; gA = (const bf16_t*)(p->ws + WS_LORA) + 256; lda = 512; gB = (const bf16_t*)(p->ws + WS_G2T); ldb = 256; gN = D; gK = 256;
            EA.O = (bf16_t*)(p->ws + WS_RG); EA.ldc = D; EA.mode = 0; break;
        case OP_SCAN1: phase_scan1(p, (LAS float*)(lds + wave * 12288), wave, lane); break;
        case OP_COMBINE: phase_combine(p, (LAS float*)lds, tid); break;
        case OP_SCAN2: phase_scan2(p, (LAS float*)(lds + wave * 12288), wave, lane); break;
        case OP_POST: phase_rwkv_post(p, w); break;
        case OP_NORM_MLP: convert_mlp_weights(p, w, layer); phase_norm(p, w, layer, 1); break;
        case OP_GEMM_UP: gk = 1; gA = (const bf16_t*)(p->ws + WS_A); lda = D; gB = (const bf16_t*)(p->ws + WS_W1T); ldb = D; gN = FFD; gK = D;
            EA.O = (bf16_t*)(p->ws + WS_B); EA.ldc = FFD; EA.mode = 1; break;
        case OP_GEMM_DOWN: gk = 2; gA = (const bf16_t*)(p->ws + WS_B); lda = FFD; gB = (const bf16_t*)(p->ws + WS_W2T); ldb = FFD; gN = D; gK = FFD; ER.gate3 = modl + 5 * D; break;
        default: break;
        }
        if (gk == 1) run_gemm(lds, gA, lda, gB, ldb, gN, gK, EA, tid);
        else if (gk == 2) run_gemm(lds, gA, lda, gB, ldb, gN, gK, ER, tid);
}

#if N_LAUNCH_MODE == 1
__global__ void __launch_bounds__(512, 2) trunk_fwd(Params p_) {
    extern __shared__ __attribute__((aligned(16))) unsigned char lds_raw[];
    LAS unsigned char* lds = (LAS unsigned char*)lds_raw;
    cg::grid_group grid = cg::this_grid();
    const int ph_lo = p_.ph_lo, ph_hi = p_.ph_hi;
    volatile LAS unsigned* bst = (volatile LAS unsigned*)(lds + LDS_BST);
    if (threadIdx.x < 2) bst[threadIdx.x] = 0u;
    __syncthreads();
    XcdBarrier xbar = xcd_barrier_post((unsigned*)(p_.ws + WS_BAR), bst);
    for (int pc = ph_lo; pc < ph_hi; ++pc) {
        KP p = (KP)__builtin_amdgcn_kernarg_segment_ptr(); asm volatile("" : "+s"(p));
        int layer, op; decode_phase(pc, layer, op);
        const int nrep = (((p->repmask >> op) & 1) && ((((p->repmask >> 20) & 0xF) == 0) || ((p->repmask >> (20 + layer)) & 1))) ? 2 : 1;
        for (int rep = 0; rep < nrep; ++rep) {
            int tid = threadIdx.x; asm volatile("" : "+v"(tid));
            run_op(p, layer, op, lds, tid);
        }
        if (pc + 1 < ph_hi) { if (pc == ph_lo) grid.sync(); else xcd_barrier(xbar); }
    }
}
#else
template <int OP> __global__ void __launch_bounds__(512, 2) k_op(Params p_) {
    extern __shared__ __attribute__((aligned(16))) unsigned char lds_raw[];
    KP p = (KP)__builtin_amdgcn_kernarg_segment_ptr();
    run_op(p, p_.ph_lo, OP, (LAS unsigned char*)lds_raw, threadIdx.x);
}

#endif
extern "C" void kernel_launch(void* const* d_in, const int* in_sizes, int n_in, void* d_out, int out_size, void* d_ws, size_t ws_size, hipStream_t stream) {
    static int grid = 0;
    if (grid == 0) {
        if (n_in != 40 || ws_size < WS_END || out_size != 54525952) { fprintf(stderr, "kernel_launch: unexpected problem (n_in %d, ws %zu, out %d)\n", n_in, ws_size, out_size); grid = -1; return; }
        int dev = 0, cus = 0, per_cu = 0;
        if (hipGetDevice(&dev) != hipSuccess || hipDeviceGetAttribute(&cus, hipDeviceAttributeMultiprocessorCount, dev) != hipSuccess) { grid = -1; return; }
#if N_LAUNCH_MODE == 1
        if (hipFuncSetAttribute((const void*)trunk_fwd, hipFuncAttributeMaxDynamicSharedMemorySize, LDS_BYTES) != hipSuccess) { fprintf(stderr, "kernel_launch: hipFuncSetAttribute failed\n"); grid = -1; return; }
        if (hipOccupancyMaxActiveBlocksPerMultiprocessor(&per_cu, (const void*)trunk_fwd, 512, LDS_BYTES) != hipSuccess || per_cu < 1) { fprintf(stderr, "kernel_launch: occupancy query says %d\n", per_cu); grid = -1; return; }
#else
        per_cu = 1;
#endif
        grid = cus * per_cu;
        if (grid > 256) grid = 256;
    }
    if (grid < 0) return;
    if (hipMemsetAsync((char*)d_ws + WS_BAR, 0, 16384, stream) != hipSuccess) { fprintf(stderr, "kernel_launch: memset failed\n"); return; }
    Params p{};
    for (int i = 0; i < 40; ++i) p.in[i] = (const float*)d_in[i];
    p.out = (float*)d_out; p.ws = (unsigned char*)d_ws; p.repmask = REPMASK; p.pad = 0;
#if N_LAUNCH_MODE == 1
    p.ph_lo = 0; p.ph_hi = NPHASES;
    void* args[] = {&p};
    hipError_t e = hipLaunchCooperativeKernel((const void*)trunk_fwd, dim3(grid), dim3(512), args, LDS_BYTES, stream);
    if (e != hipSuccess) fprintf(stderr, "cooperative launch failed: %s (grid %d)\n", hipGetErrorString(e), grid);
#else
    for (int ph = 0; ph < NPHASES; ++ph) {
        int layer, op; decode_phase(ph, layer, op);
        p.ph_lo = layer; p.ph_hi = 0;
#define LOP(X) case X: { static bool once##X = false; if (!once##X) { (void)hipFuncSetAttribute((const void*)k_op<X>, hipFuncAttributeMaxDynamicSharedMemorySize, LDS_BYTES); once##X = true; } hipLaunchKernelGGL(k_op<X>, dim3(grid), dim3(512), LDS_BYTES, stream, p); } break;
        switch (op) { LOP(0) LOP(1) LOP(2) LOP(3) LOP(4) LOP(5) LOP(6) LOP(7) LOP(8) LOP(9) LOP(10) LOP(11) LOP(12) LOP(13) LOP(14) LOP(15) LOP(16) default: break; }
#undef LOP
    }
#endif
}
```

Baseline: 2.894 ms.

## Prefetch next-layer weight conversion into idle GEMM blocks and restructure RWKV phases

Next-layer MLP and mixer weight transposes now run on idle blocks (192-255) during the output-projection and down GEMMs, using double-buffered MLP weight slots, instead of inside the norm phases. The RWKV token-shift mix is applied per mu inside the norm pass, which lets the S1 GEMM use K=1024 with a per-column-group A stride, and S1/S2 GEMM ops are split into sub-GEMMs that merge the S2B phase away. The scan kernel is templated on rows per lane and V/Y presence, with DPP reductions. Weight loads in tmat are vectorised, and a debug barrier-repeat flag is added. The cost is more workspace, more writes from the norm pass, and a dependence on gridDim being 256.

```diff
diff --git a/kernel.hip b/kernel.hip
--- a/kernel.hip
+++ b/kernel.hip
@@ -17,7 +17,7 @@
 __host__ __device__ __forceinline__ int perm32(int rho) { const int n = rho >> 4, i = rho & 15; return 8 * (i >> 2) + 4 * n + (i & 3); }
 
 struct Unit { int pm, pn; };
-struct Gemm { const bf16_t* A; const bf16_t* Bt; int lda, ldb, M, N, K; };
+struct Gemm { const bf16_t* A; const bf16_t* Bt; int lda, ldb, M, N, K; size_t a_gstride; };
 
 struct StaticOrder {
     int nM, nN, nwg, G, c;
@@ -70,7 +70,7 @@
 #pragma unroll
                 for (int n = 0; n < 2; ++n) acc[a][b][m][n] = (f32x4){0.f, 0.f, 0.f, 0.f};
     bf16x8 At[4][2], B0[2][2], B1[2][2];
-    const char* cA = (const char*)g.A + (size_t)cur.pm * tstepA; const char* cB = (const char*)g.Bt + (size_t)cur.pn * tstepB;
+    const char* cA = (const char*)g.A + (size_t)cur.pm * tstepA + (size_t)(cur.pn >> 2) * g.a_gstride; const char* cB = (const char*)g.Bt + (size_t)cur.pn * tstepB;
     S.a_ready(cur);
     if constexpr (SP2) {
         PG8_STAGE(PG8_SB(0, 0), cB, voffB); PG8_STAGE(PG8_SB(0, 1), cB + hstepB, voffB); PG8_STAGE(PG8_SA(0, 0), cA, voffA); PG8_STAGE(PG8_SA(0, 1), cA + hstepA, voffA);
@@ -87,7 +87,7 @@
     }
     for (;;) {
         const bool has_next = S.next(ui + 1, nxt);
-        const char* nA = has_next ? (const char*)g.A + (size_t)nxt.pm * tstepA : cA; const char* nB = has_next ? (const char*)g.Bt + (size_t)nxt.pn * tstepB : cB;
+        const char* nA = has_next ? (const char*)g.A + (size_t)nxt.pm * tstepA + (size_t)(nxt.pn >> 2) * g.a_gstride : cA; const char* nB = has_next ? (const char*)g.Bt + (size_t)nxt.pn * tstepB : cB;
         for (int t = 0; t < nt; t += 2) {
             const bool last = (t == nt - 2);
             const char* a1 = cA + (size_t)(t + 1) * kstep;
@@ -176,12 +176,15 @@
 constexpr size_t WS_A = 53 * MiB;
 constexpr size_t WS_B = 101 * MiB;
 constexpr size_t WS_C = 197 * MiB;
-constexpr size_t WS_END = 341 * MiB;
-constexpr size_t WS_W1T = WS_A + 24 * MiB, WS_W2T = WS_A + 32 * MiB;
+constexpr size_t WS_MLPW = 341 * MiB;
+constexpr size_t WS_END = 373 * MiB;
+DI size_t ws_w1t(int layer) { return WS_MLPW + (size_t)(layer & 1) * 16 * MiB; }
+DI size_t ws_w2t(int layer) { return WS_MLPW + (size_t)(layer & 1) * 16 * MiB + 8 * MiB; }
 constexpr size_t WS_QKV = WS_B, WS_AO = WS_B + 72 * MiB;
 constexpr size_t WS_LORA = WS_B + 72 * MiB;
 constexpr size_t WS_RG = WS_A, WS_RAO = WS_A + 24 * MiB, WS_TS = WS_A + 24 * MiB;
 constexpr size_t WS_E = WS_C, WS_AA = WS_C + 48 * MiB, WS_Y = WS_C + 96 * MiB;
+constexpr size_t WS_XS = WS_C;
 constexpr size_t WS_VTC = WS_C, WS_VTL = WS_C + 32 * MiB, WS_KC = WS_C + 48 * MiB, WS_KF = WS_C + 64 * MiB;
 constexpr size_t WS_S1T = WS_W;
 constexpr size_t WS_S2T = WS_W + 14 * MiB;
@@ -214,12 +217,12 @@
 
 struct EpiAct {
     static constexpr bool PERM = true, AFTER_DRAIN = false;
-    bf16_t* O; int ldc; int mode; bf16_t* O2; int ldc2; const float* b0; const float* b1;
+    bf16_t* O; int ldc; int mode; bf16_t* O2; int ldc2; const float* b0; const float* b1; int pn_off;
     DI void operator()(const pg8::f32x4 (&acc)[2][2][4][2], const pg8::Unit& u, int wr, int wc, int fr, int fq) const {
         const int row0 = u.pm * 256 + wr * 64 + fr;
         bf16_t* base = O; int ld = ldc; int colt = u.pn * 256; int act0 = 0, act1 = 0; const float* bias = nullptr; float cmul = 1.f;
         if (mode == 1) { act0 = act1 = 1; }
-        else if (mode == 2) { if (u.pn >= 12) { base = O2; ld = ldc2; colt = (u.pn - 12) * 256; act0 = (u.pn == 12) ? 2 : 3; act1 = 0; } }
+        else if (mode == 2) { const int pn = u.pn + pn_off; if (pn >= 12) { base = O2; ld = ldc2; colt = (pn - 12) * 256; act0 = (pn == 12) ? 2 : 3; act1 = 0; } }
         else if (mode == 3) { act0 = act1 = 4; if (u.pn < 8) { bias = b0 + u.pn * 256; cmul = 0.6065306597126334f; base = O + (size_t)(u.pn >> 2) * M_ALL * D; colt = (u.pn & 3) * 256; }
                               else { bias = b1 + (u.pn - 8) * 256; base = O2 + (size_t)((u.pn - 8) >> 2) * M_ALL * D; colt = (u.pn & 3) * 256; ld = ldc2; } }
         const int cw = wc * 32 + 8 * fq;
@@ -277,8 +280,8 @@
     }
 };
 
-template <class Epi> DI void run_gemm(LAS unsigned char* lds, const bf16_t* A, int lda, const bf16_t* Bt, int ldb, int N, int K, const Epi& E, int tid) {
-    pg8::Gemm g{A, Bt, lda, ldb, M_ALL, N, K}; pg8::StaticOrder S; S.init(M_ALL, N, (int)gridDim.x, (int)blockIdx.x);
+template <class Epi> DI void run_gemm(LAS unsigned char* lds, const bf16_t* A, int lda, const bf16_t* Bt, int ldb, int N, int K, const Epi& E, int tid, size_t a_gstride = 0) {
+    pg8::Gemm g{A, Bt, lda, ldb, M_ALL, N, K, a_gstride}; pg8::StaticOrder S; S.init(M_ALL, N, (int)gridDim.x, (int)blockIdx.x);
     pg8::gemm_phase<Epi, pg8::StaticOrder, true, true>(lds, g, S, E, tid);
 }
 
@@ -286,8 +289,12 @@
     const int k0 = 64 * kb, n0 = 32 * nb;
     const int c = lane & 7;
     if (W) {
-#pragma unroll 8
-        for (int i = 0; i < 32; ++i) { const int kk = 2 * i + (lane >> 5); float w = W[(size_t)(k0 + kk) * N + n0 + (lane & 31)]; if (ks) w *= ks[k0 + kk]; scr[kk * 33 + (lane & 31)] = w; }
+        f32x4 wv[8];
+#pragma unroll
+        for (int i = 0; i < 8; ++i) wv[i] = *(const f32x4*)(W + (size_t)(k0 + 8 * i + (lane >> 3)) * N + n0 + (lane & 7) * 4);
+#pragma unroll
+        for (int i = 0; i < 8; ++i) { const int kk = 8 * i + (lane >> 3); f32x4 v = wv[i]; if (ks) v *= ks[k0 + kk];
+            LAS float* d = scr + kk * 33 + (lane & 7) * 4; d[0] = v.x; d[1] = v.y; d[2] = v.z; d[3] = v.w; }
         asm volatile("s_waitcnt lgkmcnt(0)" ::: "memory");
 #pragma unroll
         for (int j = 0; j < 4; ++j) { const int n = (lane >> 3) + 8 * j; const LAS float* s = scr + (8 * c) * 33 + n;
@@ -325,7 +332,6 @@
         bf16_t* s1 = (bf16_t*)(ws + WS_S1T); const float* mu = p->in[19];
         for (int m = 0; m < 3; ++m) {
             tmat(w, ib, p->in[20] + (size_t)m * D * D, D, D, s1, 2048, m * 1024, 0, nullptr);
-            tmat(w, ib, p->in[20] + (size_t)m * D * D, D, D, s1, 2048, m * 1024, 1024, mu + m * D);
         }
         for (int d = 0; d < 2; ++d) {
             tmat(w, ib, p->in[22] + (size_t)d * D * 64, D, 64, s1, 2048, 3072 + d * 64, 0, nullptr);
@@ -348,11 +354,8 @@
         tmat(w, ib, p->in[34], D, D, (bf16_t*)(ws + WS_RWO), D, 0, 0, nullptr);
     }
 }
-DI void convert_mlp_weights(KP p, const WaveCtx& w, int layer) {
-    int ib = 0;
-    tmat(w, ib, p->in[11] + (size_t)layer * D * FFD, D, FFD, (bf16_t*)(p->ws + WS_W1T), D, 0, 0, nullptr);
-    tmat(w, ib, p->in[12] + (size_t)layer * D * FFD, FFD, D, (bf16_t*)(p->ws + WS_W2T), FFD, 0, 0, nullptr);
-}
+DI void convert_w1(KP p, const WaveCtx& w, int layer) { int ib = 0; tmat(w, ib, p->in[11] + (size_t)layer * D * FFD, D, FFD, (bf16_t*)(p->ws + ws_w1t(layer)), D, 0, 0, nullptr); }
+DI void convert_w2(KP p, const WaveCtx& w, int layer) { int ib = 0; tmat(w, ib, p->in[12] + (size_t)layer * D * FFD, FFD, D, (bf16_t*)(p->ws + ws_w2t(layer)), FFD, 0, 0, nullptr); }
 
 DI void phase_mod(KP p, LAS unsigned char* lds, const int tid) {
     LAS float* sl = (LAS float*)lds;
@@ -416,7 +419,7 @@
 }
 DI void phase_norm_rwkv(KP p, const WaveCtx& w, int layer) {
     const float* mod = (const float*)(p->ws + WS_MOD) + (size_t)layer * 3 * MODW;
-    bf16_t* A2 = (bf16_t*)(p->ws + WS_A);
+    bf16_t* A2 = (bf16_t*)(p->ws + WS_A); bf16_t* XS = (bf16_t*)(p->ws + WS_XS);
     for (int row = w.gw; row < M_ALL; row += w.ngw) {
         const float* mc = mod + cond_of_row(row) * MODW;
         int t, T; if (row < M_CTX) { t = row & 255; T = T_CTX; } else { t = (row - M_CTX) & 2047; T = T_LAT; }
@@ -431,6 +434,12 @@
             u32x2 v; v.x = cvtpk(hc[j].x, hc[j].y); v.y = cvtpk(hc[j].z, hc[j].w); o[64 * j] = v;
             const f32x4 xx = 0.5f * (hp[j] + hn[j]) - hc[j];
             u32x2 q; q.x = cvtpk(xx.x, xx.y); q.y = cvtpk(xx.z, xx.w); o[256 + 64 * j] = q;
+#pragma unroll
+            for (int m = 0; m < 3; ++m) {
+                const f32x4 muv = ((const f32x4*)(p->in[19] + m * D))[w.lane + 64 * j]; const f32x4 xs = hc[j] + xx * muv;
+                u32x2 r; r.x = cvtpk(xs.x, xs.y); r.y = cvtpk(xs.z, xs.w);
+                ((u32x2*)(XS + ((size_t)m * M_ALL + row) * D))[w.lane + 64 * j] = r;
+            }
         }
     }
 }
@@ -771,24 +780,26 @@
     bf16_t* yout;
     float* fin;
 };
-DI void scan_run(KP p, const ScanRun& R, LAS float* sm, int lane) {
+template <int NR, bool HASV, bool HASY>
+DI void scan_run(KP p, const ScanRun& R, LAS float* sm, int lane, int rowbase) {
     const bf16_t* RKV = (const bf16_t*)(p->ws + WS_B);
     const bf16_t* E = (const bf16_t*)(p->ws + WS_E) + (size_t)R.dir * M_ALL * D;
     const bf16_t* AA = (const bf16_t*)(p->ws + WS_AA) + (size_t)R.dir * M_ALL * D;
     const int rg = lane >> 3, ks = lane & 7;
     const int st = lane >> 3, cs = lane & 7;
     const int hc = R.h * 64 + cs * 8;
+    const int row_l = rowbase + NR * rg;
     float kkw[8], kaw[8];
 #pragma unroll
     for (int e = 0; e < 8; ++e) { kkw[e] = p->in[29][hc + e]; kaw[e] = p->in[30][hc + e]; }
-    f32x2 s[8][4];
-#pragma unroll
-    for (int i = 0; i < 8; ++i)
+    f32x2 s[NR][4];
+#pragma unroll
+    for (int i = 0; i < NR; ++i)
 #pragma unroll
         for (int q = 0; q < 4; ++q) {
             f32x2 v = {0.f, 0.f};
-            if (R.init) v = *(const f32x2*)(R.init + (8 * rg + i) * 64 + 8 * ks + 2 * q);
-            else if (R.init_ident) { v.x = (8 * rg + i == 8 * ks + 2 * q) ? 1.f : 0.f; v.y = (8 * rg + i == 8 * ks + 2 * q + 1) ? 1.f : 0.f; }
+            if (R.init) v = *(const f32x2*)(R.init + (row_l + i) * 64 + 8 * ks + 2 * q);
+            else if (R.init_ident) { v.x = (row_l + i == 8 * ks + 2 * q) ? 1.f : 0.f; v.y = (row_l + i == 8 * ks + 2 * q + 1) ? 1.f : 0.f; }
             s[i][q] = v;
         }
     const int sgn = R.dir ? -1 : 1;
@@ -797,14 +808,14 @@
     auto issue = [&](int c) {
         const int t = R.t_first + sgn * (c * 8 + st);
         const size_t row = (size_t)(R.row0 + t);
-        gr = *(const u32x4*)(RKV + row * 3072 + hc); gk = *(const u32x4*)(RKV + row * 3072 + 1024 + hc); gv = *(const u32x4*)(RKV + row * 3072 + 2048 + hc);
+        gr = *(const u32x4*)(RKV + row * 3072 + hc); gk = *(const u32x4*)(RKV + row * 3072 + 1024 + hc); if (HASV) gv = *(const u32x4*)(RKV + row * 3072 + 2048 + hc);
         ge = *(const u32x4*)(E + row * D + hc); ga = *(const u32x4*)(AA + row * D + hc);
     };
     issue(0);
     for (int c = 0; c < nch; ++c) {
         {
             float fr[8], fk[8], fv[8], fe[8], fa[8];
-            unpack8(gr, fr); unpack8(gk, fk); unpack8(gv, fv); unpack8(ge, fe); unpack8(ga, fa);
+            unpack8(gr, fr); unpack8(gk, fk); if (HASV) unpack8(gv, fv); unpack8(ge, fe); unpack8(ga, fa);
             float ss = 0.f; float kk[8];
 #pragma unroll
             for (int e = 0; e < 8; ++e) { kk[e] = fk[e] * kkw[e]; ss += kk[e] * kk[e]; }
@@ -820,46 +831,63 @@
             for (int e = 0; e < 8; ++e) wv[e] = __expf(-fe[e]);
             o0 = (f32x4){wv[0], wv[1], wv[2], wv[3]}; o1 = (f32x4){wv[4], wv[5], wv[6], wv[7]}; *(LAS f32x4*)(d + 64) = o0; *(LAS f32x4*)(d + 68) = o1;
             o0 = (f32x4){kk[0] * fa[0], kk[1] * fa[1], kk[2] * fa[2], kk[3] * fa[3]}; o1 = (f32x4){kk[4] * fa[4], kk[5] * fa[5], kk[6] * fa[6], kk[7] * fa[7]}; *(LAS f32x4*)(d + 128) = o0; *(LAS f32x4*)(d + 132) = o1;
-            float kd[8];
-#pragma unroll
-            for (int e = 0; e < 8; ++e) kd[e] = fk[e] * (1.f + (fa[e] - 1.f) * kaw[e]);
-            o0 = (f32x4){kd[0], kd[1], kd[2], kd[3]}; o1 = (f32x4){kd[4], kd[5], kd[6], kd[7]}; *(LAS f32x4*)(d + 192) = o0; *(LAS f32x4*)(d + 196) = o1;
-            o0 = (f32x4){fr[0], fr[1], fr[2], fr[3]}; o1 = (f32x4){fr[4], fr[5], fr[6], fr[7]}; *(LAS f32x4*)(d + 256) = o0; *(LAS f32x4*)(d + 260) = o1;
-            if (R.kind == 1) { o0 = (f32x4){0.f, 0.f, 0.f, 0.f}; o1 = o0; } else { o0 = (f32x4){fv[0], fv[1], fv[2], fv[3]}; o1 = (f32x4){fv[4], fv[5], fv[6], fv[7]}; }
-            *(LAS f32x4*)(d + 320) = o0; *(LAS f32x4*)(d + 324) = o1;
+            if (HASV) {
+                float kd[8];
+#pragma unroll
+                for (int e = 0; e < 8; ++e) kd[e] = fk[e] * (1.f + (fa[e] - 1.f) * kaw[e]);
+                o0 = (f32x4){kd[0], kd[1], kd[2], kd[3]}; o1 = (f32x4){kd[4], kd[5], kd[6], kd[7]}; *(LAS f32x4*)(d + 192) = o0; *(LAS f32x4*)(d + 196) = o1;
+                o0 = (f32x4){fv[0], fv[1], fv[2], fv[3]}; o1 = (f32x4){fv[4], fv[5], fv[6], fv[7]}; *(LAS f32x4*)(d + 320) = o0; *(LAS f32x4*)(d + 324) = o1;
+            }
+            if (HASY) { o0 = (f32x4){fr[0], fr[1], fr[2], fr[3]}; o1 = (f32x4){fr[4], fr[5], fr[6], fr[7]}; *(LAS f32x4*)(d + 256) = o0; *(LAS f32x4*)(d + 260) = o1; }
         }
         if (c + 1 < nch) issue(c + 1);
         asm volatile("s_waitcnt lgkmcnt(0)" ::: "memory");
 #pragma unroll 2
         for (int q8 = 0; q8 < 8; ++q8) {
             const LAS float* b = sm + q8 * 384;
-            f32x2 A[4], W[4], Bv[4], KD[4], Rr[4]; float V[8];
+            f32x2 A[4], W[4], Bv[4], KD[4], Rr[4]; float V[NR];
             { const f32x4 x0 = *(const LAS f32x4*)(b + 8 * ks), x1 = *(const LAS f32x4*)(b + 8 * ks + 4); A[0] = (f32x2){x0.x, x0.y}; A[1] = (f32x2){x0.z, x0.w}; A[2] = (f32x2){x1.x, x1.y}; A[3] = (f32x2){x1.z, x1.w}; }
             { const f32x4 x0 = *(const LAS f32x4*)(b + 64 + 8 * ks), x1 = *(const LAS f32x4*)(b + 64 + 8 * ks + 4); W[0] = (f32x2){x0.x, x0.y}; W[1] = (f32x2){x0.z, x0.w}; W[2] = (f32x2){x1.x, x1.y}; W[3] = (f32x2){x1.z, x1.w}; }
             { const f32x4 x0 = *(const LAS f32x4*)(b + 128 + 8 * ks), x1 = *(const LAS f32x4*)(b + 128 + 8 * ks + 4); Bv[0] = (f32x2){x0.x, x0.y}; Bv[1] = (f32x2){x0.z, x0.w}; Bv[2] = (f32x2){x1.x, x1.y}; Bv[3] = (f32x2){x1.z, x1.w}; }
-            { const f32x4 x0 = *(const LAS f32x4*)(b + 192 + 8 * ks), x1 = *(const LAS f32x4*)(b + 192 + 8 * ks + 4); KD[0] = (f32x2){x0.x, x0.y}; KD[1] = (f32x2){x0.z, x0.w}; KD[2] = (f32x2){x1.x, x1.y}; KD[3] = (f32x2){x1.z, x1.w}; }
-            { const f32x4 x0 = *(const LAS f32x4*)(b + 256 + 8 * ks), x1 = *(const LAS f32x4*)(b + 256 + 8 * ks + 4); Rr[0] = (f32x2){x0.x, x0.y}; Rr[1] = (f32x2){x0.z, x0.w}; Rr[2] = (f32x2){x1.x, x1.y}; Rr[3] = (f32x2){x1.z, x1.w}; }
-            { const f32x4 x0 = *(const LAS f32x4*)(b + 320 + 8 * rg), x1 = *(const LAS f32x4*)(b + 320 + 8 * rg + 4); V[0] = x0.x; V[1] = x0.y; V[2] = x0.z; V[3] = x0.w; V[4] = x1.x; V[5] = x1.y; V[6] = x1.z; V[7] = x1.w; }
-            float sa[8];
-#pragma unroll
-            for (int i = 0; i < 8; ++i) { f32x2 a2 = s[i][0] * A[0]; a2 += s[i][1] * A[1]; a2 += s[i][2] * A[2]; a2 += s[i][3] * A[3]; sa[i] = a2.x + a2.y; }
-#pragma unroll
-            for (int i = 0; i < 8; ++i) sa[i] = sum8(sa[i]);
-            float y[8];
-#pragma unroll
-            for (int i = 0; i < 8; ++i) {
-                const f32x2 sa2 = {sa[i], sa[i]}, v2 = {V[i], V[i]};
+            if (HASV) {
+                { const f32x4 x0 = *(const LAS f32x4*)(b + 192 + 8 * ks), x1 = *(const LAS f32x4*)(b + 192 + 8 * ks + 4); KD[0] = (f32x2){x0.x, x0.y}; KD[1] = (f32x2){x0.z, x0.w}; KD[2] = (f32x2){x1.x, x1.y}; KD[3] = (f32x2){x1.z, x1.w}; }
+                { const f32x4 x0 = *(const LAS f32x4*)(b + 320 + row_l); V[0] = x0.x; V[1] = x0.y; V[2] = x0.z; V[3] = x0.w;
+                  if (NR == 8) { const f32x4 x1 = *(const LAS f32x4*)(b + 320 + row_l + 4); V[NR - 4] = x1.x; V[NR - 3] = x1.y; V[NR - 2] = x1.z; V[NR - 1] = x1.w; } }
+            }
+            if (HASY) { const f32x4 x0 = *(const LAS f32x4*)(b + 256 + 8 * ks), x1 = *(const LAS f32x4*)(b + 256 + 8 * ks + 4); Rr[0] = (f32x2){x0.x, x0.y}; Rr[1] = (f32x2){x0.z, x0.w}; Rr[2] = (f32x2){x1.x, x1.y}; Rr[3] = (f32x2){x1.z, x1.w}; }
+            float sa[NR];
+#pragma unroll
+            for (int i = 0; i < NR; ++i) { f32x2 a2 = s[i][0] * A[0]; a2 += s[i][1] * A[1]; a2 += s[i][2] * A[2]; a2 += s[i][3] * A[3]; sa[i] = a2.x + a2.y; }
+#pragma unroll
+            for (int i = 0; i < NR; ++i) sa[i] += dpp_mov<0xB1>(sa[i]);
+#pragma unroll
+            for (int i = 0; i < NR; ++i) sa[i] += dpp_mov<0x4E>(sa[i]);
+#pragma unroll
+            for (int i = 0; i < NR; ++i) sa[i] += dpp_mov<0x141>(sa[i]);
+            float y[NR];
+#pragma unroll
+            for (int i = 0; i < NR; ++i) {
+                const f32x2 sa2 = {sa[i], sa[i]};
                 f32x2 y2 = {0.f, 0.f};
 #pragma unroll
-                for (int q = 0; q < 4; ++q) { f32x2 tq = s[i][q] * W[q]; tq += sa2 * Bv[q]; tq += v2 * KD[q]; s[i][q] = tq; y2 += tq * Rr[q]; }
+                for (int q = 0; q < 4; ++q) { f32x2 tq = s[i][q] * W[q]; tq += sa2 * Bv[q]; if (HASV) { const f32x2 v2 = {V[i], V[i]}; tq += v2 * KD[q]; } s[i][q] = tq; if (HASY) y2 += tq * Rr[q]; }
                 y[i] = y2.x + y2.y;
             }
-            if (R.yout) {
-#pragma unroll
-                for (int i = 0; i < 8; ++i) y[i] = sum8(y[i]);
+            if (HASY) {
+#pragma unroll
+                for (int i = 0; i < NR; ++i) y[i] += dpp_mov<0xB1>(y[i]);
+#pragma unroll
+                for (int i = 0; i < NR; ++i) y[i] += dpp_mov<0x4E>(y[i]);
+#pragma unroll
+                for (int i = 0; i < NR; ++i) y[i] += dpp_mov<0x141>(y[i]);
                 if (ks == 0) {
                     const int t = R.t_first + sgn * (c * 8 + q8);
-                    *(u32x4*)(R.yout + (size_t)(R.row0 + t) * D + R.h * 64 + 8 * rg) = pack8(y);
+                    bf16_t* yp = R.yout + (size_t)(R.row0 + t) * D + R.h * 64 + row_l;
+                    if (NR == 8) { float y8[8];
+#pragma unroll
+                        for (int i = 0; i < 8; ++i) y8[i] = y[i < NR ? i : 0];
+                        *(u32x4*)yp = pack8(y8); }
+                    else { u32x2 wv; wv.x = cvtpk(y[0], y[1]); wv.y = cvtpk(y[2], y[3]); *(u32x2*)yp = wv; }
                 }
             }
         }
@@ -867,8 +895,8 @@
     }
     if (R.fin) {
 #pragma unroll
-        for (int i = 0; i < 8; ++i) {
-            float* fp = R.fin + (8 * rg + i) * 64 + 8 * ks;
+        for (int i = 0; i < NR; ++i) {
+            float* fp = R.fin + (row_l + i) * 64 + 8 * ks;
             *(f32x4*)(fp) = (f32x4){s[i][0].x, s[i][0].y, s[i][1].x, s[i][1].y}; *(f32x4*)(fp + 4) = (f32x4){s[i][2].x, s[i][2].y, s[i][3].x, s[i][3].y};
         }
     }
@@ -876,17 +904,16 @@
 constexpr int LSEG = 128, NSEG = 16;
 DI void lat_scan_ids(int scan, int& b, int& h, int& dir) { b = scan >> 5; h = (scan >> 1) & 15; dir = scan & 1; }
 DI void phase_scan1(KP p, LAS float* sm, int wave, int lane) {
-    const int gw = blockIdx.x * 8 + wave;
     bf16_t* Y = (bf16_t*)(p->ws + WS_Y); float* SEGF = (float*)(p->ws + WS_SEGF);
-    for (int slot = gw; slot < 2048; slot += gridDim.x * 8) {
-        if (slot < 1024) {
-            const int b = slot >> 5, h = (slot >> 1) & 15, dir = slot & 1;
+    for (int blk = blockIdx.x; blk < 256; blk += gridDim.x) {
+        if (wave < 4) {
+            const int slot = blk * 4 + wave; const int b = slot >> 5, h = (slot >> 1) & 15, dir = slot & 1;
             ScanRun R; R.row0 = b * 256; R.h = h; R.dir = dir; R.t_first = dir ? 255 : 0; R.nsteps = 256; R.kind = 0; R.init = nullptr; R.init_ident = 0;
             R.yout = Y + (size_t)dir * M_ALL * D; R.fin = p->out + O_RW + (size_t)((b * 2 + dir) * 16 + h) * 4096;
-            scan_run(p, R, sm, lane);
+            scan_run<8, true, true>(p, R, sm, lane, 0);
         } else {
             for (int sub = 0; sub < 2; ++sub) {
-                const int q = (slot - 1024) * 2 + sub; if (q >= 1984) break;
+                const int q = (blk * 4 + (wave - 4)) * 2 + sub; if (q >= 1984) break;
                 int scan, seg, kind;
                 if (q < 1024) { scan = q >> 4; seg = q & 15; kind = 0; } else { const int q2 = q - 1024; scan = q2 / 15; seg = 1 + q2 % 15; kind = 1; }
                 int b, h, dir; lat_scan_ids(scan, b, h, dir);
@@ -894,7 +921,9 @@
                 R.init = (kind == 0 && seg == 0) ? p->in[4] + (size_t)((b * 2 + dir) * 16 + h) * 4096 : nullptr; R.init_ident = kind;
                 R.yout = (kind == 0 && seg == 0) ? Y + (size_t)dir * M_ALL * D : nullptr;
                 R.fin = SEGF + ((size_t)(scan * NSEG + seg) * 2 + kind) * 4096;
-                scan_run(p, R, sm, lane);
+                if (kind == 1) scan_run<8, false, false>(p, R, sm, lane, 0);
+                else if (seg == 0) scan_run<8, true, true>(p, R, sm, lane, 0);
+                else scan_run<8, true, false>(p, R, sm, lane, 0);
             }
         }
     }
@@ -935,12 +964,12 @@
 }
 DI void phase_scan2(KP p, LAS float* sm, int wave, int lane) {
     bf16_t* Y = (bf16_t*)(p->ws + WS_Y); const float* TS = (const float*)(p->ws + WS_TS);
-    if (wave >= 4) return;
-    for (int q2 = blockIdx.x * 4 + wave; q2 < 960; q2 += gridDim.x * 4) {
+    for (int u = blockIdx.x * 8 + wave; u < 1920; u += gridDim.x * 8) {
+        const int q2 = u >> 1, half = u & 1;
         const int scan = q2 / 15, seg = 1 + q2 % 15; int b, h, dir; lat_scan_ids(scan, b, h, dir);
         ScanRun R; R.row0 = M_CTX + b * 2048; R.h = h; R.dir = dir; R.t_first = dir ? (2047 - LSEG * seg) : LSEG * seg; R.nsteps = LSEG; R.kind = 0;
         R.init = TS + (size_t)(scan * NSEG + seg) * 4096; R.init_ident = 0; R.yout = Y + (size_t)dir * M_ALL * D; R.fin = nullptr;
-        scan_run(p, R, sm, lane);
+        scan_run<4, true, true>(p, R, sm, lane, half * 32);
     }
 }
 DI void phase_rwkv_post(KP p, const WaveCtx& w) {
@@ -1040,7 +1069,7 @@
 
 
 constexpr int LDS_BYTES = 147456;
-constexpr int NPHASES = 37;
+constexpr int NPHASES = 36;
 constexpr int LDS_BST = 139264;
 
 #ifndef REPMASK
@@ -1056,46 +1085,65 @@
 __host__ __device__ inline void decode_phase(int pc, int& layer, int& op) {
     if (pc == 0) { layer = 0; op = OP_P0; return; }
     int r = pc - 1;
-    if (r < 8) layer = 0; else if (r < 20) { layer = 1; r -= 8; } else if (r < 28) { layer = 2; r -= 20; } else { layer = 3; r -= 28; }
+    if (r < 8) layer = 0; else if (r < 19) { layer = 1; r -= 8; } else if (r < 27) { layer = 2; r -= 19; } else { layer = 3; r -= 27; }
     if (layer != 1) { op = (r < 5) ? (OP_NORM + r) : (OP_NORM_MLP + (r - 5)); }
-    else { op = (r < 8) ? (OP_NORM_R + r) : (r == 8 ? OP_GEMM_WO : OP_NORM_MLP + (r - 9)); }
+    else { op = (r < 3) ? (OP_NORM_R + r) : (r < 7 ? OP_SCAN1 + (r - 3) : (r == 7 ? OP_GEMM_WO : OP_NORM_MLP + (r - 8))); }
 }
 DI void run_op(KP p, int layer, int op, LAS unsigned char* lds, const int tid) {
         const int lane = tid & 63, wave = __builtin_amdgcn_readfirstlane(tid >> 6);
         WaveCtx w; w.gw = blockIdx.x * 8 + wave; w.ngw = gridDim.x * 8; w.lane = lane; w.scr = (LAS float*)(lds + wave * 16384);
         const int kind = layer % 3, j = layer / 3;
         const float* modl = (const float*)(p->ws + WS_MOD) + (size_t)layer * 3 * MODW;
-        int gk = 0;
+        int gk = 0, nsub = 1;
         const bf16_t* gA = nullptr; const bf16_t* gB = nullptr; int lda = 0, ldb = 0, gN = 0, gK = 0;
-        EpiAct EA{nullptr, 0, 0, nullptr, 0, nullptr, nullptr}; EpiRes ER{p->out + O_X, nullptr};
+        EpiAct EA{nullptr, 0, 0, nullptr, 0, nullptr, nullptr, 0}; EpiRes ER{p->out + O_X, nullptr};
         if (!((PHMASK >> op) & 1u)) op = -1;
         switch (op) {
-        case OP_P0: phase_mod(p, lds, tid); convert_mixer_weights(p, w, 0); break;
-        case OP_NORM: if (layer > 0) convert_mixer_weights(p, w, layer); phase_norm(p, w, layer, 0); break;
+        case OP_P0: phase_mod(p, lds, tid); convert_mixer_weights(p, w, 0); convert_w1(p, w, 0); convert_w2(p, w, 0); break;
+        case OP_NORM: if (layer > 0 && gridDim.x != 256) convert_mixer_weights(p, w, layer); phase_norm(p, w, layer, 0); break;
         case OP_GEMM_QKV: { const int ldq = kind == 0 ? 3072 : 1536; gk = 1; gA = (const bf16_t*)(p->ws + WS_A); lda = D; gB = (const bf16_t*)(p->ws + WS_WQKVT); ldb = D; gN = ldq; gK = D;
             EA.O = (bf16_t*)(p->ws + WS_QKV); EA.ldc = ldq; EA.mode = 0; } break;
         case OP_QKPREP: { const AttnCfg cfg = make_cfg(p, kind, j); phase_qkprep(p, w, cfg, lds + wave * 16384); } break;
         case OP_ATTN: if (kind == 0) phase_attn_da(p, layer, wave, lane, (LAS float*)(lds + wave * 16384)); else phase_attn_swa(p, wave, lane); break;
         case OP_GEMM_WO: gk = 2; gA = (const bf16_t*)(p->ws + (kind == 1 ? WS_RAO : WS_AO)); lda = D; gB = (const bf16_t*)(p->ws + (kind == 1 ? WS_RWO : WS_WOT)); ldb = D; gN = D; gK = D; ER.gate3 = modl + 2 * D; break;
-        case OP_NORM_R: convert_mixer_weights(p, w, layer); phase_norm_rwkv(p, w, layer); break;
-        case OP_GEMM_S1: gk = 1; gA = (const bf16_t*)(p->ws + WS_A); lda = 2048; gB = (const bf16_t*)(p->ws + WS_S1T); ldb = 2048; gN = 3584; gK = 2048;
-            EA.O = (bf16_t*)(p->ws + WS_B); EA.ldc = 3072; EA.mode = 2; EA.O2 = (bf16_t*)(p->ws + WS_LORA); EA.ldc2 = 512; break;
-        case OP_GEMM_S2A: gk = 1; gA = (const bf16_t*)(p->ws + WS_LORA); lda = 512; gB = (const bf16_t*)(p->ws + WS_S2T); ldb = 256; gN = 4096; gK = 256;
-            EA.O = (bf16_t*)(p->ws + WS_E); EA.ldc = D; EA.mode = 3; EA.O2 = (bf16_t*)(p->ws + WS_AA); EA.ldc2 = D; EA.b0 = p->in[21]; EA.b1 = p->in[24]; break;
-        case OP_GEMM_S2B: gk = 1; gA = (const bf16_t*)(p->ws + WS_LORA) + 256; lda = 512; gB = (const bf16_t*)(p->ws + WS_G2T); ldb = 256; gN = D; gK = 256;
-            EA.O = (bf16_t*)(p->ws + WS_RG); EA.ldc = D; EA.mode = 0; break;
+        case OP_NORM_R: if (gridDim.x != 256) convert_mixer_weights(p, w, layer); phase_norm_rwkv(p, w, layer); break;
+        case OP_GEMM_S1: gk = 1; nsub = 2; break;
+        case OP_GEMM_S2A: gk = 1; nsub = 2; break;
         case OP_SCAN1: phase_scan1(p, (LAS float*)(lds + wave * 12288), wave, lane); break;
         case OP_COMBINE: phase_combine(p, (LAS float*)lds, tid); break;
         case OP_SCAN2: phase_scan2(p, (LAS float*)(lds + wave * 12288), wave, lane); break;
         case OP_POST: phase_rwkv_post(p, w); break;
-        case OP_NORM_MLP: convert_mlp_weights(p, w, layer); phase_norm(p, w, layer, 1); break;
-        case OP_GEMM_UP: gk = 1; gA = (const bf16_t*)(p->ws + WS_A); lda = D; gB = (const bf16_t*)(p->ws + WS_W1T); ldb = D; gN = FFD; gK = D;
+        case OP_NORM_MLP: if (layer > 0 && gridDim.x != 256) { convert_w1(p, w, layer); convert_w2(p, w, layer); } phase_norm(p, w, layer, 1); break;
+        case OP_GEMM_UP: gk = 1; gA = (const bf16_t*)(p->ws + WS_A); lda = D; gB = (const bf16_t*)(p->ws + ws_w1t(layer)); ldb = D; gN = FFD; gK = D;
             EA.O = (bf16_t*)(p->ws + WS_B); EA.ldc = FFD; EA.mode = 1; break;
-        case OP_GEMM_DOWN: gk = 2; gA = (const bf16_t*)(p->ws + WS_B); lda = FFD; gB = (const bf16_t*)(p->ws + WS_W2T); ldb = FFD; gN = D; gK = FFD; ER.gate3 = modl + 5 * D; break;
+        case OP_GEMM_DOWN: gk = 2; gA = (const bf16_t*)(p->ws + WS_B); lda = FFD; gB = (const bf16_t*)(p->ws + ws_w2t(layer)); ldb = FFD; gN = D; gK = FFD; ER.gate3 = modl + 5 * D; break;
         default: break;
         }
-        if (gk == 1) run_gemm(lds, gA, lda, gB, ldb, gN, gK, EA, tid);
-        else if (gk == 2) run_gemm(lds, gA, lda, gB, ldb, gN, gK, ER, tid);
+        if (gk == 1) {
+            for (int sub = 0; sub < nsub; ++sub) {
+                size_t ags = 0;
+                if (op == OP_GEMM_S1) {
+                    if (sub == 0) { gA = (const bf16_t*)(p->ws + WS_XS); lda = D; gB = (const bf16_t*)(p->ws + WS_S1T); ldb = 2048; gN = 3072; gK = D; ags = (size_t)M_ALL * D * 2;
+                        EA.O = (bf16_t*)(p->ws + WS_B); EA.ldc = 3072; EA.mode = 0; EA.pn_off = 0; }
+                    else { gA = (const bf16_t*)(p->ws + WS_A); lda = 2048; gB = (const bf16_t*)(p->ws + WS_S1T) + (size_t)3072 * 2048; ldb = 2048; gN = 512; gK = 2048; ags = 0;
+                        EA.O = (bf16_t*)(p->ws + WS_B); EA.ldc = 3072; EA.mode = 2; EA.O2 = (bf16_t*)(p->ws + WS_LORA); EA.ldc2 = 512; EA.pn_off = 12; }
+                } else if (op == OP_GEMM_S2A) {
+                    if (sub == 0) { gA = (const bf16_t*)(p->ws + WS_LORA); lda = 512; gB = (const bf16_t*)(p->ws + WS_S2T); ldb = 256; gN = 4096; gK = 256;
+                        EA.O = (bf16_t*)(p->ws + WS_E); EA.ldc = D; EA.mode = 3; EA.O2 = (bf16_t*)(p->ws + WS_AA); EA.ldc2 = D; EA.b0 = p->in[21]; EA.b1 = p->in[24]; EA.pn_off = 0; }
+                    else { gA = (const bf16_t*)(p->ws + WS_LORA) + 256; lda = 512; gB = (const bf16_t*)(p->ws + WS_G2T); ldb = 256; gN = D; gK = 256;
+                        EA.O = (bf16_t*)(p->ws + WS_RG); EA.ldc = D; EA.mode = 0; EA.pn_off = 0; }
+                }
+                run_gemm(lds, gA, lda, gB, ldb, gN, gK, EA, tid, ags);
+            }
+        }
+        else if (gk == 2) {
+            run_gemm(lds, gA, lda, gB, ldb, gN, gK, ER, tid);
+            if (gridDim.x == 256 && blockIdx.x >= 192 && layer < 3) {
+                WaveCtx wi; wi.gw = (blockIdx.x - 192) * 8 + wave; wi.ngw = 512; wi.lane = lane; wi.scr = w.scr;
+                if (op == OP_GEMM_WO) convert_w1(p, wi, layer + 1);
+                else { convert_w2(p, wi, layer + 1); convert_mixer_weights(p, wi, layer + 1); }
+            }
+        }
 }
 
 #if N_LAUNCH_MODE == 1
@@ -1116,7 +1164,7 @@
             int tid = threadIdx.x; asm volatile("" : "+v"(tid));
             run_op(p, layer, op, lds, tid);
         }
-        if (pc + 1 < ph_hi) { if (pc == ph_lo) grid.sync(); else xcd_barrier(xbar); }
+        if (pc + 1 < ph_hi) { if (pc == ph_lo) grid.sync(); else { xcd_barrier(xbar); if (p->repmask & 0x40000000) { xcd_barrier(xbar); xcd_barrier(xbar); } } }
     }
 }
 #else
```

Result: faster. 2.814 ms, median of 2 (-2.8%).
